# Performance work log

Measured on AMD Instinct MI355X. Metric: run time of the kernel, lower is better.

Reference implementation:

```python
"""One inference step (prompt group + sample group, same weights) of a YOCO-style hybrid decoder trunk.

Layer pattern (DEPTH=2): layer 0 = RMSNorm -> short gated convolution mixer -> residual, RMSNorm -> SwiGLU -> residual;
layer 1 = RMSNorm -> native sparse attention (compressed / selected / sliding-window branches, sigmoid-gated) -> residual,
RMSNorm -> SwiGLU -> residual; final RMSNorm. The NSA layer reads ONE shared K/V set (all three branches) projected
from the residual stream leaving the last short-conv layer (after its FFN). No positional encoding in attention (NoPE).

Inputs:
  x_prompt (BATCH, SEQ, D_MODEL), x_sample (DEC_BATCH, DEC_SEQ, D_MODEL)
  cache_cmp_kv, cache_slc_kv (N_POOL, PAGE_SIZE, 2, N_KV_HEADS, HEAD_DIM): paged raw K/V rows (k=0, v=1) of the
      compressed and selected branches, N_POOL = DEC_BATCH*N_PAGES + DEC_BATCH*N_PAGES//4
  state_win_kv (DEC_BATCH, min(WINDOW, PAST_LEN), 2, N_KV_HEADS, HEAD_DIM): last window-branch K/V rows
  state_conv (N_A, DEC_BATCH, CONV_W-1, D_CONV): last conv-input rows of each short-conv layer
  page_table (DEC_BATCH, N_PAGES) int32, then the weights.
Returns (y_prompt, y_sample, conv_p, conv_s, cmp_p, cmp_s, slc_p, slc_s, win_p, win_s):
  y_prompt (BATCH, SEQ, D_MODEL); y_sample (DEC_BATCH, DEC_SEQ, D_MODEL)
  conv_p (N_A, BATCH, CONV_W-1, D_CONV); conv_s (N_A, DEC_BATCH, CONV_W-1, D_CONV)
  cmp_p, slc_p (BATCH, SEQ, 2, N_KV_HEADS, HEAD_DIM): new rows; cmp_s, slc_s (DEC_BATCH, DEC_SEQ, 2, N_KV_HEADS, HEAD_DIM)
  win_p (BATCH, min(WINDOW, SEQ), 2, N_KV_HEADS, HEAD_DIM); win_s (DEC_BATCH, min(WINDOW, PAST_LEN+DEC_SEQ), 2, N_KV_HEADS, HEAD_DIM)
"""
import jax, jax.numpy as jnp
from jax import lax

D_MODEL = 1024
BATCH = 2
SEQ = 8192
DEPTH = 2
DEC_BATCH = 128
DEC_SEQ = 8
PAST_LEN = 2048
PAGE_SIZE = 128

N_A = DEPTH // 2
N_B = DEPTH - N_A
D_CONV = D_MODEL
CONV_W = 3
N_HEADS = 16
HEAD_DIM = D_MODEL // N_HEADS
N_KV_HEADS = 4
GROUP = N_HEADS // N_KV_HEADS
CMP_BLK = 32
CMP_STRIDE = 16
CMP_RATIO = CMP_BLK // CMP_STRIDE
CMP_HID = HEAD_DIM
SEL_BLK = 64
TOP_N = 16
WINDOW = 512
Q_BLK = 64
D_FF = ((8 * D_MODEL // 3 + 255) // 256) * 256
RMS_EPS = 1e-6
BIG = 1e9
NEG = -1e30


def rmsnorm(x, w):
    xf = x.astype(jnp.float32)
    y = xf * lax.rsqrt(jnp.mean(xf * xf, axis=-1, keepdims=True) + RMS_EPS)
    return (y * w.astype(jnp.float32)).astype(x.dtype)


def swiglu(x, w_in, w_out):
    g, u = jnp.split(x @ w_in, 2, axis=-1)
    return (jax.nn.silu(g) * u) @ w_out


def short_conv_mixer(xn, w_in, conv_w, w_out, prefix):
    b, c, u = jnp.split(xn @ w_in, 3, axis=-1)
    v = c * u
    vp = jnp.concatenate([prefix.astype(v.dtype), v], axis=1)
    T = v.shape[1]
    conv = conv_w[0] * vp[:, 0:T]
    for j in range(1, CONV_W):
        conv = conv + conv_w[j] * vp[:, j:j + T]
    return (b * conv) @ w_out, vp[:, -(CONV_W - 1):]


def masked_softmax(s, mask):
    s = jnp.where(mask, s, NEG)
    m = jnp.max(s, axis=-1, keepdims=True)
    e = jnp.where(mask, jnp.exp(s - m), 0.0)
    return e / jnp.maximum(jnp.sum(e, axis=-1, keepdims=True), 1e-30)


def shared_kv(h, kv_norm_w, kv_w):
    N, T, _ = h.shape
    return (rmsnorm(h, kv_norm_w) @ kv_w).reshape(N, T, 3, 2, N_KV_HEADS, HEAD_DIM)


def compress(kv, cmp_pe, cmp_w1, cmp_w2):
    N, L = kv.shape[:2]
    kv = jnp.pad(kv, ((0, 0), (0, (-L) % CMP_STRIDE), (0, 0), (0, 0), (0, 0)))
    C = kv.shape[1] // CMP_STRIDE
    NC = C - CMP_RATIO + 1
    chunks = kv.reshape(N, C, CMP_STRIDE, 2, N_KV_HEADS, HEAD_DIM)
    w1 = cmp_w1.reshape(2, CMP_RATIO, CMP_STRIDE, HEAD_DIM, CMP_HID)
    part = jnp.einsum('ncjkgd,krjdh->rnckgh', chunks, w1)
    pre = part[0, :, 0:NC]
    for r in range(1, CMP_RATIO):
        pre = pre + part[r, :, r:r + NC]
    pe_bias = jnp.einsum('kjd,kjdh->kh', cmp_pe, cmp_w1)
    hid = jax.nn.silu(pre + pe_bias[:, None, :])
    out = jnp.einsum('nckgh,khe->nckge', hid, cmp_w2)
    ends = jnp.arange(NC) * CMP_STRIDE + CMP_BLK - 1
    return out, ends


def sel_blocks(kv):
    N, L = kv.shape[:2]
    kv = jnp.pad(kv, ((0, 0), (0, (-L) % SEL_BLK), (0, 0), (0, 0), (0, 0)))
    kv = kv.reshape(N, -1, SEL_BLK, 2, N_KV_HEADS, HEAD_DIM)
    return jnp.moveaxis(kv, 4, 1)


def query_side(xn, w_in):
    N, T, _ = xn.shape
    proj = xn @ w_in
    q = proj[..., :N_HEADS * HEAD_DIM].reshape(N, T, N_KV_HEADS, GROUP, HEAD_DIM) * (HEAD_DIM ** -0.5)
    g = jax.nn.sigmoid(proj[..., N_HEADS * HEAD_DIM:].astype(jnp.float32)).astype(xn.dtype)
    return q, g.reshape(N, T, N_KV_HEADS, GROUP, 3)


def nsa_block(q, g, q_pos, kvc, cmp_end, kvs, kvw, kw_pos):
    N, T = q.shape[:2]
    s_c = jnp.einsum('ntgrd,ncgd->ntgrc', q, kvc[:, :, 0]).astype(jnp.float32)
    mask_c = (cmp_end[None, :] <= q_pos[:, None])[None, :, None, None, :]
    p_c = masked_softmax(s_c, mask_c)
    o_c = jnp.einsum('ntgrc,ncgd->ntgrd', p_c.astype(kvc.dtype), kvc[:, :, 1])
    NC = kvc.shape[1]
    NSEL = kvs.shape[2]
    c_start = jnp.arange(NC) * CMP_STRIDE
    s_start = jnp.arange(NSEL) * SEL_BLK
    overlap = jnp.clip(jnp.minimum(c_start[:, None] + CMP_BLK, s_start[None, :] + SEL_BLK)
                       - jnp.maximum(c_start[:, None], s_start[None, :]), 0, None)
    agg = overlap.astype(jnp.float32) / CMP_STRIDE
    imp = jnp.einsum('ntgrc,cj->ntgj', p_c, agg)
    valid = s_start[None, :] <= q_pos[:, None]
    cur = (q_pos // SEL_BLK)[:, None]
    j = jnp.arange(NSEL)[None, :]
    forced = (j == 0) | (j == cur) | (j == cur - 1)
    score = jnp.where((valid & forced)[None, :, None, :], BIG,
                      jnp.where(valid[None, :, None, :], imp, -BIG))
    _, idx = lax.top_k(score, min(TOP_N, NSEL))
    K = idx.shape[-1]
    n_ix = jnp.arange(N)[:, None, None, None]
    g_ix = jnp.arange(N_KV_HEADS)[None, None, :, None]
    sel = kvs[n_ix, g_ix, idx]
    sel = sel.reshape(N, T, N_KV_HEADS, K * SEL_BLK, 2, HEAD_DIM)
    tok = (idx[..., None] * SEL_BLK + jnp.arange(SEL_BLK)).reshape(N, T, N_KV_HEADS, K * SEL_BLK)
    mask_s = (tok <= q_pos[None, :, None, None])[:, :, :, None, :]
    s_s = jnp.einsum('ntgrd,ntgkd->ntgrk', q, sel[..., 0, :]).astype(jnp.float32)
    p_s = masked_softmax(s_s, mask_s)
    o_s = jnp.einsum('ntgrk,ntgkd->ntgrd', p_s.astype(sel.dtype), sel[..., 1, :])
    s_w = jnp.einsum('ntgrd,nkgd->ntgrk', q, kvw[:, :, 0]).astype(jnp.float32)
    mask_w = ((kw_pos[None, :] <= q_pos[:, None]) & (kw_pos[None, :] >= q_pos[:, None] - WINDOW)
              & (kw_pos[None, :] >= 0))[None, :, None, None, :]
    p_w = masked_softmax(s_w, mask_w)
    o_w = jnp.einsum('ntgrk,nkgd->ntgrd', p_w.astype(kvw.dtype), kvw[:, :, 1])
    return g[..., 0:1] * o_c + g[..., 1:2] * o_s + g[..., 2:3] * o_w


def nsa_prompt(xn, w_in, w_out, ctx):
    kvc, cmp_end, kvs, kvw = ctx
    N, T, _ = xn.shape
    q, g = query_side(xn, w_in)
    nb = T // Q_BLK
    kvw_pad = jnp.pad(kvw, ((0, 0), (WINDOW, 0), (0, 0), (0, 0), (0, 0)))

    def block(args):
        qb, gb, start = args
        q_pos = start + jnp.arange(Q_BLK)
        kw = lax.dynamic_slice_in_dim(kvw_pad, start, WINDOW + Q_BLK, axis=1)
        kw_pos = start - WINDOW + jnp.arange(WINDOW + Q_BLK)
        return nsa_block(qb, gb, q_pos, kvc, cmp_end, kvs, kw, kw_pos)

    def to_blocks(a):
        return a.reshape(N, nb, Q_BLK, *a.shape[2:]).swapaxes(0, 1)

    o = lax.map(block, (to_blocks(q), to_blocks(g), jnp.arange(nb) * Q_BLK))
    o = o.swapaxes(0, 1).reshape(N, T, N_HEADS * HEAD_DIM)
    return o @ w_out


def nsa_sample(xn, w_in, w_out, ctx):
    kvc, cmp_end, kvs, kvw, kw_pos = ctx
    N, T, _ = xn.shape
    q, g = query_side(xn, w_in)

    def step(args):
        qt, gt, pos = args
        return nsa_block(qt[:, None], gt[:, None], pos[None], kvc, cmp_end, kvs, kvw, kw_pos)[:, 0]

    o = lax.map(step, (q.swapaxes(0, 1), g.swapaxes(0, 1), PAST_LEN + jnp.arange(T)))
    o = o.swapaxes(0, 1).reshape(N, T, N_HEADS * HEAD_DIM)
    return o @ w_out


def prompt_kv_side(h, kv_norm_w, kv_w, cmp_pe, cmp_w1, cmp_w2):
    kv = shared_kv(h, kv_norm_w, kv_w)
    kvc, ends = compress(kv[:, :, 0], cmp_pe, cmp_w1, cmp_w2)
    kvs = sel_blocks(kv[:, :, 1])
    kvw = kv[:, :, 2]
    keep = min(WINDOW, h.shape[1])
    return (kvc, ends, kvs, kvw), (kv[:, :, 0], kv[:, :, 1], kvw[:, -keep:])


def sample_kv_side(h, cache_cmp_kv, cache_slc_kv, state_win_kv, page_table, kv_norm_w, kv_w, cmp_pe, cmp_w1, cmp_w2):
    N, T, _ = h.shape
    kv = shared_kv(h, kv_norm_w, kv_w)

    def past(pool):
        return pool[page_table].reshape(N, -1, 2, N_KV_HEADS, HEAD_DIM)

    full_cmp = jnp.concatenate([past(cache_cmp_kv), kv[:, :, 0]], axis=1)
    full_slc = jnp.concatenate([past(cache_slc_kv), kv[:, :, 1]], axis=1)
    kvc, ends = compress(full_cmp, cmp_pe, cmp_w1, cmp_w2)
    kvs = sel_blocks(full_slc)
    win = jnp.concatenate([state_win_kv, kv[:, :, 2]], axis=1)
    w_len = state_win_kv.shape[1]
    kw_pos = PAST_LEN - w_len + jnp.arange(w_len + T)
    keep = min(WINDOW, PAST_LEN + T)
    return (kvc, ends, kvs, win, kw_pos), (kv[:, :, 0], kv[:, :, 1], win[:, -keep:])


def trunk(x, conv_prefix, kv_side, nsa_mixer, norm_w, final_norm_w, a_in_w, a_conv_w, a_out_w,
          b_in_w, b_out_w, ffn_in_w, ffn_out_w):
    h = x
    conv_states = []
    ctx, kv_rows = None, None
    for l in range(DEPTH):
        xn = rmsnorm(h, norm_w[l, 0])
        if l < N_A:
            y, st = short_conv_mixer(xn, a_in_w[l], a_conv_w[l], a_out_w[l], conv_prefix[l])
            conv_states.append(st)
        else:
            if l == N_A:
                ctx, kv_rows = kv_side(h)
            y = nsa_mixer(xn, b_in_w[l - N_A], b_out_w[l - N_A], ctx)
        h = h + y
        h = h + swiglu(rmsnorm(h, norm_w[l, 1]), ffn_in_w[l], ffn_out_w[l])
    return rmsnorm(h, final_norm_w), jnp.stack(conv_states), kv_rows


def setup_inputs(seed: int = 0) -> dict:
    key = jax.random.key(seed)
    ks = jax.random.split(key, 24)
    f32 = jnp.float32

    def nrm(k, shape, scale):
        return jax.random.normal(k, shape, f32) * scale

    n_pages = PAST_LEN // PAGE_SIZE
    n_used = DEC_BATCH * n_pages
    n_pool = n_used + max(1, n_used // 4)
    page_table = jax.random.permutation(ks[0], n_pool)[:n_used].reshape(DEC_BATCH, n_pages).astype(jnp.int32)
    kv_row = (2, N_KV_HEADS, HEAD_DIM)
    qg = N_HEADS * HEAD_DIM + 3 * N_HEADS
    return {
        'x_prompt': nrm(ks[1], (BATCH, SEQ, D_MODEL), 1.0),
        'x_sample': nrm(ks[2], (DEC_BATCH, DEC_SEQ, D_MODEL), 1.0),
        'cache_cmp_kv': nrm(ks[3], (n_pool, PAGE_SIZE) + kv_row, 1.0),
        'cache_slc_kv': nrm(ks[4], (n_pool, PAGE_SIZE) + kv_row, 1.0),
        'state_win_kv': nrm(ks[5], (DEC_BATCH, min(WINDOW, PAST_LEN)) + kv_row, 1.0),
        'state_conv': nrm(ks[6], (N_A, DEC_BATCH, CONV_W - 1, D_CONV), 1.0),
        'page_table': page_table,
        'norm_w': 1.0 + nrm(ks[7], (DEPTH, 2, D_MODEL), 0.02),
        'final_norm_w': 1.0 + nrm(ks[8], (D_MODEL,), 0.02),
        'a_in_w': nrm(ks[9], (N_A, D_MODEL, 3 * D_CONV), D_MODEL ** -0.5),
        'a_conv_w': nrm(ks[10], (N_A, CONV_W, D_CONV), CONV_W ** -0.5),
        'a_out_w': nrm(ks[11], (N_A, D_CONV, D_MODEL), D_CONV ** -0.5),
        'b_in_w': nrm(ks[12], (N_B, D_MODEL, qg), D_MODEL ** -0.5),
        'b_out_w': nrm(ks[13], (N_B, N_HEADS * HEAD_DIM, D_MODEL), (N_HEADS * HEAD_DIM) ** -0.5),
        'kv_norm_w': 1.0 + nrm(ks[14], (D_MODEL,), 0.02),
        'kv_w': nrm(ks[15], (D_MODEL, 3 * 2 * N_KV_HEADS * HEAD_DIM), D_MODEL ** -0.5),
        'cmp_pe': nrm(ks[16], (2, CMP_BLK, HEAD_DIM), 0.1),
        'cmp_w1': nrm(ks[17], (2, CMP_BLK, HEAD_DIM, CMP_HID), (CMP_BLK * HEAD_DIM) ** -0.5),
        'cmp_w2': nrm(ks[18], (2, CMP_HID, HEAD_DIM), CMP_HID ** -0.5),
        'ffn_in_w': nrm(ks[19], (DEPTH, D_MODEL, 2 * D_FF), D_MODEL ** -0.5),
        'ffn_out_w': nrm(ks[20], (DEPTH, D_FF, D_MODEL), D_FF ** -0.5),
    }


def reference(x_prompt, x_sample, cache_cmp_kv, cache_slc_kv, state_win_kv, state_conv, page_table,
              norm_w, final_norm_w, a_in_w, a_conv_w, a_out_w, b_in_w, b_out_w, kv_norm_w, kv_w,
              cmp_pe, cmp_w1, cmp_w2, ffn_in_w, ffn_out_w):
    conv_zero = jnp.zeros((N_A, x_prompt.shape[0], CONV_W - 1, D_CONV), x_prompt.dtype)
    y_prompt, conv_p, kv_rows_p = trunk(
        x_prompt, conv_zero,
        lambda h: prompt_kv_side(h, kv_norm_w, kv_w, cmp_pe, cmp_w1, cmp_w2),
        nsa_prompt, norm_w, final_norm_w, a_in_w, a_conv_w, a_out_w, b_in_w, b_out_w, ffn_in_w, ffn_out_w)
    y_sample, conv_s, kv_rows_s = trunk(
        x_sample, state_conv,
        lambda h: sample_kv_side(h, cache_cmp_kv, cache_slc_kv, state_win_kv, page_table,
                                 kv_norm_w, kv_w, cmp_pe, cmp_w1, cmp_w2),
        nsa_sample, norm_w, final_norm_w, a_in_w, a_conv_w, a_out_w, b_in_w, b_out_w, ffn_in_w, ffn_out_w)
    cmp_p, slc_p, win_p = kv_rows_p
    cmp_s, slc_s, win_s = kv_rows_s
    return (y_prompt, y_sample, conv_p, conv_s, cmp_p, cmp_s, slc_p, slc_s, win_p, win_s)
```

## Files before the change

### kernel.hip

```cpp
#include <hip/hip_runtime.h>
#include <cstdio>
#include <cstdint>
namespace pg8 {
#define PG8_LAS __attribute__((address_space(3)))
typedef unsigned short bf16_t;
typedef short bf16x8 __attribute__((ext_vector_type(8)));
typedef float f32x4 __attribute__((ext_vector_type(4)));
typedef unsigned u32x4 __attribute__((ext_vector_type(4)));
constexpr int BM = 256, BK = 64, HALF = 128, HTB = HALF * BK * 2  , STAGE_BYTES = 8 * HTB, NXCD = 8, WGM = 8;

__host__ __device__ __forceinline__ int lds_byte(int r, int c) { const int st = (r >> 4) * 2 + (c >> 5), rr = r & 15, cc = c & 31, ob = rr * 64 + cc * 2; return st * 1024 + (ob ^ (((ob >> 9) & 1) << 5)); }
__host__ __device__ __forceinline__ void stage_rc(int b, int& R, int& C) { const int st = b / 1024, sb = b % 1024, swz = sb ^ (((sb >> 9) & 1) << 5); R = (st >> 1) * 16 + swz / 64; C = (st & 1) * 32 + (swz % 64) / 2; }
__host__ __device__ __forceinline__ int perm32(int rho) { const int n = rho >> 4, i = rho & 15; return 8 * (i >> 2) + 4 * n + (i & 3); }

struct Unit { int pm, pn; };
struct Gemm { const bf16_t* A; const bf16_t* Bt; int M, N, K; };

struct StaticOrder {
    int nM, nN, nwg, G, c;
    __host__ __device__ void init(int M, int N, int G_, int c_) { nM = M / BM; nN = N / BM; nwg = nM * nN; G = G_; c = c_; }
    __host__ __device__ bool next(int i, Unit& u) const {
        const long L = (long)i * G + c; if (L >= nwg) return false;
        int wgid = (int)L; { const int q = nwg / NXCD, r = nwg % NXCD, xcd = wgid % NXCD, off = wgid / NXCD; wgid = (xcd < r ? xcd * (q + 1) : r * (q + 1) + (xcd - r) * q) + off; }
        const int nig = WGM * nN, gid = wgid / nig, fm = gid * WGM, gsz = (nM - fm) < WGM ? (nM - fm) : WGM;
        u.pm = fm + ((wgid % nig) % gsz); u.pn = (wgid % nig) / gsz; return true;
    }
    __device__ __forceinline__ void a_ready(const Unit&) const {}
    __device__ __forceinline__ void done(const Unit&) const {}
};

__device__ __forceinline__ unsigned cvt_pk_bf16(float lo, float hi) { unsigned r; asm volatile("v_cvt_pk_bf16_f32 %0, %1, %2" : "=v"(r) : "v"(lo), "v"(hi)); return r; }
constexpr int E_MP = 16384;
constexpr float E_EPS = 1e-6f;
__device__ __forceinline__ float row_rstd16(const float* ssqp, int row, int fq) {
    const f32x4 p = *(const f32x4*)(ssqp + (size_t)row * 16 + fq * 4);
    float s = (p[0] + p[1]) + (p[2] + p[3]); s += __shfl_xor(s, 16); s += __shfl_xor(s, 32);
    return __builtin_amdgcn_rsqf(s * (1.0f / 1024.0f) + E_EPS);
}
__device__ __forceinline__ u32x4 pack8(const f32x4 a, const f32x4 b) { u32x4 w; w.x = cvt_pk_bf16(a[0], a[1]); w.y = cvt_pk_bf16(a[2], a[3]); w.z = cvt_pk_bf16(b[0], b[1]); w.w = cvt_pk_bf16(b[2], b[3]); return w; }

struct EpiAin {
    static constexpr bool PERM = true, AFTER_DRAIN = false;
    bf16_t* VB; bf16_t* BB; const float* rstd;
    __device__ __forceinline__ void operator()(const f32x4 (&acc)[2][2][4][2], const Unit& u, int wr, int wc, int fr, int fq) const {
        const int row0 = u.pm * BM + wr * 64 + fr;
        if (u.pn < 8) {
            const int ch = u.pn * 128 + wc * 32 + 8 * fq;
#pragma unroll
            for (int ai = 0; ai < 2; ++ai)
#pragma unroll
                for (int m = 0; m < 4; ++m) { const int row = row0 + ai * HALF + m * 16; const float r = rstd[row], r2 = r * r;
                    const f32x4 v0 = acc[ai][0][m][0] * acc[ai][1][m][0] * r2, v1 = acc[ai][0][m][1] * acc[ai][1][m][1] * r2;
                    *(u32x4*)(VB + (size_t)row * 1024 + ch) = pack8(v0, v1); }
        } else {
            const int ch = (u.pn - 8) * 256 + wc * 32 + 8 * fq;
#pragma unroll
            for (int ai = 0; ai < 2; ++ai)
#pragma unroll
                for (int m = 0; m < 4; ++m) { const int row = row0 + ai * HALF + m * 16; const float r = rstd[row];
#pragma unroll
                    for (int bj = 0; bj < 2; ++bj) *(u32x4*)(BB + (size_t)row * 1024 + ch + bj * HALF) = pack8(acc[ai][bj][m][0] * r, acc[ai][bj][m][1] * r); }
        }
    }
};
struct EpiRes {
    static constexpr bool PERM = true, AFTER_DRAIN = false;
    const bf16_t* base; bf16_t* HB; float* ssqp;
    __device__ __forceinline__ void operator()(const f32x4 (&acc)[2][2][4][2], const Unit& u, int wr, int wc, int fr, int fq) const {
        const int row0 = u.pm * BM + wr * 64 + fr, col0 = u.pn * BM + wc * 32 + 8 * fq;
#pragma unroll
        for (int ai = 0; ai < 2; ++ai)
#pragma unroll
            for (int m = 0; m < 4; ++m) { const int row = row0 + ai * HALF + m * 16; const size_t off = (size_t)row * 1024 + col0; float ss = 0.f;
#pragma unroll
                for (int bj = 0; bj < 2; ++bj) { const u32x4 bw = *(const u32x4*)(base + off + bj * HALF);
                    f32x4 h0, h1;
                    h0[0] = __builtin_bit_cast(float, bw.x << 16) + acc[ai][bj][m][0][0]; h0[1] = __builtin_bit_cast(float, bw.x & 0xffff0000u) + acc[ai][bj][m][0][1];
                    h0[2] = __builtin_bit_cast(float, bw.y << 16) + acc[ai][bj][m][0][2]; h0[3] = __builtin_bit_cast(float, bw.y & 0xffff0000u) + acc[ai][bj][m][0][3];
                    h1[0] = __builtin_bit_cast(float, bw.z << 16) + acc[ai][bj][m][1][0]; h1[1] = __builtin_bit_cast(float, bw.z & 0xffff0000u) + acc[ai][bj][m][1][1];
                    h1[2] = __builtin_bit_cast(float, bw.w << 16) + acc[ai][bj][m][1][2]; h1[3] = __builtin_bit_cast(float, bw.w & 0xffff0000u) + acc[ai][bj][m][1][3];
                    const u32x4 o = pack8(h0, h1); *(u32x4*)(HB + off + bj * HALF) = o;
                    if (ssqp) { const float r0 = __builtin_bit_cast(float, o.x << 16), r1 = __builtin_bit_cast(float, o.x & 0xffff0000u), r2 = __builtin_bit_cast(float, o.y << 16), r3 = __builtin_bit_cast(float, o.y & 0xffff0000u),
                                            r4 = __builtin_bit_cast(float, o.z << 16), r5 = __builtin_bit_cast(float, o.z & 0xffff0000u), r6 = __builtin_bit_cast(float, o.w << 16), r7 = __builtin_bit_cast(float, o.w & 0xffff0000u);
                        ss += (r0 * r0 + r1 * r1) + (r2 * r2 + r3 * r3) + (r4 * r4 + r5 * r5) + (r6 * r6 + r7 * r7); } }
                if (ssqp) { ss += __shfl_xor(ss, 16); ss += __shfl_xor(ss, 32); if (fq == 0) ssqp[(size_t)row * 16 + u.pn * 4 + wc] = ss; }
                if (m & 1) asm volatile("" ::: "memory"); }
    }
};
struct EpiFfn {
    static constexpr bool PERM = true, AFTER_DRAIN = false;
    bf16_t* ACT; const float* ssqp;
    __device__ __forceinline__ void operator()(const f32x4 (&acc)[2][2][4][2], const Unit& u, int wr, int wc, int fr, int fq) const {
        const int row0 = u.pm * BM + wr * 64 + fr, ch = u.pn * 128 + wc * 32 + 8 * fq;
#pragma unroll
        for (int ai = 0; ai < 2; ++ai)
#pragma unroll
            for (int m = 0; m < 4; ++m) { const int row = row0 + ai * HALF + m * 16; const float r = row_rstd16(ssqp, row, fq);
                f32x4 o[2];
#pragma unroll
                for (int n = 0; n < 2; ++n)
#pragma unroll
                    for (int e = 0; e < 4; ++e) { const float g = acc[ai][0][m][n][e] * r, up = acc[ai][1][m][n][e] * r;
                        o[n][e] = g * up * __builtin_amdgcn_rcpf(1.0f + __builtin_amdgcn_exp2f(g * -1.4426950408889634f)); }
                *(u32x4*)(ACT + (size_t)row * 2816 + ch) = pack8(o[0], o[1]); }
    }
};
struct EpiKvq {
    static constexpr bool PERM = true, AFTER_DRAIN = false;
    bf16_t* KVB; bf16_t* QB; float* GT; const float* ssqp;
    float *cmp_p, *cmp_s, *slc_p, *slc_s, *win_p, *win_s;
    __device__ __forceinline__ void operator()(const f32x4 (&acc)[2][2][4][2], const Unit& u, int wr, int wc, int fr, int fq) const {
        const int row0 = u.pm * BM + wr * 64 + fr, cw = wc * 32 + 8 * fq;
#pragma unroll
        for (int ai = 0; ai < 2; ++ai)
#pragma unroll
            for (int m = 0; m < 4; ++m) { const int row = row0 + ai * HALF + m * 16; const float r = row_rstd16(ssqp, row, fq);
                if (u.pn < 6) {
                    const int br = u.pn >> 1; float* orow = nullptr;
                    if (row < E_MP) { if (br == 0) orow = cmp_p + (size_t)row * 512; else if (br == 1) orow = slc_p + (size_t)row * 512;
                        else { const int t = row & 8191; if (t >= 7680) orow = win_p + ((size_t)(row >> 13) * 512 + (t - 7680)) * 512; } }
                    else { const int rs = row - E_MP; if (br == 0) orow = cmp_s + (size_t)rs * 512; else if (br == 1) orow = slc_s + (size_t)rs * 512;
                        else orow = win_s + ((size_t)(rs >> 3) * 512 + 504 + (rs & 7)) * 512; }
#pragma unroll
                    for (int bj = 0; bj < 2; ++bj) { const int col = u.pn * BM + bj * HALF + cw; const f32x4 a = acc[ai][bj][m][0] * r, b = acc[ai][bj][m][1] * r;
                        *(u32x4*)(KVB + (size_t)row * 1536 + col) = pack8(a, b);
                        if (orow) { *(f32x4*)(orow + (col & 511)) = a; *(f32x4*)(orow + (col & 511) + 4) = b; } }
                } else if (u.pn < 10) {
#pragma unroll
                    for (int bj = 0; bj < 2; ++bj) { const int col = (u.pn - 6) * BM + bj * HALF + cw;
                        *(u32x4*)(QB + (size_t)row * 1024 + col) = pack8(acc[ai][0 + bj][m][0] * r, acc[ai][0 + bj][m][1] * r); }
                } else {
                    if (cw < 48) {
                        f32x4 s0, s1;
#pragma unroll
                        for (int e = 0; e < 4; ++e) { s0[e] = __builtin_amdgcn_rcpf(1.0f + __builtin_amdgcn_exp2f(acc[ai][0][m][0][e] * r * -1.4426950408889634f));
                                                      s1[e] = __builtin_amdgcn_rcpf(1.0f + __builtin_amdgcn_exp2f(acc[ai][0][m][1][e] * r * -1.4426950408889634f)); }
                        *(f32x4*)(GT + (size_t)row * 48 + cw) = s0; *(f32x4*)(GT + (size_t)row * 48 + cw + 4) = s1; }
                }
            }
    }
};

struct SubOrder {
    int pm0, nM, nwg, Gs, cl;
    __host__ __device__ void init(int pm0_, int nM_, int nN_, int Gs_, int cl_) { pm0 = pm0_; nM = nM_; nwg = nM_ * nN_; Gs = Gs_; cl = cl_; }
    __host__ __device__ bool next(int i, Unit& u) const { if (cl < 0 || cl >= Gs) return false; const int L = i * Gs + cl; if (L >= nwg) return false; u.pm = pm0 + L % nM; u.pn = L / nM; return true; }
    __device__ __forceinline__ void a_ready(const Unit&) const {}
    __device__ __forceinline__ void done(const Unit&) const {}
};
template <class Epi, class Sched, bool ALIGN_EPI = false, bool SP2 = false>
__device__ __forceinline__ void gemm_phase(PG8_LAS unsigned char* lds, const Gemm g, const Sched& S, const Epi& E) {
    const int tid = threadIdx.x, wid = __builtin_amdgcn_readfirstlane(tid >> 6), lane = tid & 63, wr = wid >> 2, wc = wid & 3, fr = lane & 15, fq = lane >> 4;
    const int K = g.K, nt = K / BK;
    unsigned voffA[2], voffB[2];
#pragma unroll
    for (int i = 0; i < 2; ++i) { int R, C; stage_rc(tid * 16 + i * 8192, R, C); const int Rb = Epi::PERM ? ((R & ~31) + perm32(R & 31)) : R;
        voffA[i] = (unsigned)(R * K + C) * 2u; voffB[i] = (unsigned)(Rb * K + C) * 2u; }
    const size_t kstep = (size_t)(BK * 2);
    const size_t hstep = (size_t)HALF * K * 2;
    const size_t tstep = 2 * hstep;
    const unsigned ldsw = (unsigned)wid * 1024u;
    const int aoff = lds_byte(wr * 64 + fr, fq * 8), boff = lds_byte(wc * 32 + fr, fq * 8);
#define PG8_SA(b, h) (((b) * 2 + (h)) * HTB)
#define PG8_SB(b, h) ((4 + (b) * 2 + (h)) * HTB)
#define PG8_STAGE(bufoff, gbase, voff) do { _Pragma("unroll") for (int _i = 0; _i < 2; ++_i) \
        __builtin_amdgcn_global_load_lds((const unsigned*)((const char*)(gbase) + (voff)[_i]), (PG8_LAS unsigned*)(lds + (bufoff) + ldsw + _i * 8192), 16, 0, 0); } while (0)
#define PG8_LDA(dst, b, h) do { _Pragma("unroll") for (int m = 0; m < 4; ++m) _Pragma("unroll") for (int k = 0; k < 2; ++k) dst[m][k] = *(const PG8_LAS bf16x8*)(lds + PG8_SA(b, h) + aoff + m * 2048 + k * 1024); } while (0)
#define PG8_LDB(dst, b, h) do { _Pragma("unroll") for (int n = 0; n < 2; ++n) _Pragma("unroll") for (int k = 0; k < 2; ++k) dst[n][k] = *(const PG8_LAS bf16x8*)(lds + PG8_SB(b, h) + boff + n * 2048 + k * 1024); } while (0)
#define PG8_MMA(ai, bj, At, Bt) do { __builtin_amdgcn_s_setprio(1); _Pragma("unroll") for (int m = 0; m < 4; ++m) _Pragma("unroll") for (int n = 0; n < 2; ++n) _Pragma("unroll") for (int k = 0; k < 2; ++k) \
        acc[ai][bj][m][n] = __builtin_amdgcn_mfma_f32_16x16x32_bf16(Bt[n][k], At[m][k], acc[ai][bj][m][n], 0, 0, 0); __builtin_amdgcn_s_setprio(0); } while (0)
#define PG8_WAIT_V(n) asm volatile("s_waitcnt vmcnt(" #n ")" ::: "memory")
#define PG8_WAIT_L(n) asm volatile("s_waitcnt lgkmcnt(" #n ")" ::: "memory")
#define PG8_BAR __builtin_amdgcn_s_barrier()
#define PG8_SCHED __builtin_amdgcn_sched_barrier(0)
    Unit cur, nxt; int ui = 0;
    if (!S.next(0, cur)) return;
    f32x4 acc[2][2][4][2];
#pragma unroll
    for (int a = 0; a < 2; ++a)
#pragma unroll
        for (int b = 0; b < 2; ++b)
#pragma unroll
            for (int m = 0; m < 4; ++m)
#pragma unroll
                for (int n = 0; n < 2; ++n) acc[a][b][m][n] = (f32x4){0.f, 0.f, 0.f, 0.f};
    bf16x8 At[4][2], B0[2][2], B1[2][2];
    const char* cA = (const char*)g.A + (size_t)cur.pm * tstep; const char* cB = (const char*)g.Bt + (size_t)cur.pn * tstep;
    S.a_ready(cur);
    if constexpr (SP2) {
        PG8_STAGE(PG8_SB(0, 0), cB, voffB); PG8_STAGE(PG8_SB(0, 1), cB + hstep, voffB); PG8_STAGE(PG8_SA(0, 0), cA, voffA); PG8_STAGE(PG8_SA(0, 1), cA + hstep, voffA);
        if (wr == 1) PG8_BAR;
        PG8_WAIT_V(2); PG8_BAR;
        PG8_STAGE(PG8_SB(1, 0), cB + kstep, voffB); PG8_STAGE(PG8_SA(1, 0), cA + kstep, voffA); PG8_STAGE(PG8_SB(1, 1), cB + hstep + kstep, voffB);
        PG8_WAIT_V(6); PG8_BAR;
    } else {
        PG8_STAGE(PG8_SB(0, 0), cB, voffB); PG8_STAGE(PG8_SA(0, 0), cA, voffA); PG8_STAGE(PG8_SB(0, 1), cB + hstep, voffB); PG8_STAGE(PG8_SA(0, 1), cA + hstep, voffA);
        if (wr == 1) PG8_BAR;
        PG8_WAIT_V(4); PG8_BAR;
        PG8_STAGE(PG8_SB(1, 0), cB + kstep, voffB); PG8_STAGE(PG8_SA(1, 0), cA + kstep, voffA); PG8_STAGE(PG8_SB(1, 1), cB + hstep + kstep, voffB);
        PG8_WAIT_V(6); PG8_BAR;
    }
    for (;;) {
        const bool has_next = S.next(ui + 1, nxt);
        const char* nA = has_next ? (const char*)g.A + (size_t)nxt.pm * tstep : cA; const char* nB = has_next ? (const char*)g.Bt + (size_t)nxt.pn * tstep : cB;
        for (int t = 0; t < nt; t += 2) {
            const bool last = (t == nt - 2);
            const char* a1 = cA + (size_t)(t + 1) * kstep;
            const char* a2 = last ? nA : cA + (size_t)(t + 2) * kstep; const char* b2 = last ? nB : cB + (size_t)(t + 2) * kstep;
            const char* a3 = a2 + kstep; const char* b3 = b2 + kstep;
            if (last && has_next) S.a_ready(nxt);
            if constexpr (SP2) {
            PG8_LDB(B0, 0, 0); PG8_LDB(B1, 0, 1); PG8_SCHED; PG8_LDA(At, 0, 0); PG8_STAGE(PG8_SA(1, 1), a1 + hstep, voffA);
            PG8_WAIT_V(8); PG8_WAIT_L(0); PG8_BAR; PG8_MMA(0, 0, At, B0); PG8_MMA(0, 1, At, B1); PG8_BAR; PG8_SCHED;
            PG8_LDA(At, 0, 1); PG8_STAGE(PG8_SB(0, 0), b2, voffB); PG8_STAGE(PG8_SB(0, 1), b2 + hstep, voffB); PG8_STAGE(PG8_SA(0, 0), a2, voffA);
            PG8_WAIT_V(8); PG8_WAIT_L(0); PG8_BAR; PG8_MMA(1, 0, At, B0); PG8_MMA(1, 1, At, B1); PG8_BAR; PG8_SCHED;
            PG8_LDB(B0, 1, 0); PG8_LDB(B1, 1, 1); PG8_SCHED; PG8_LDA(At, 1, 0); PG8_STAGE(PG8_SA(0, 1), a2 + hstep, voffA);
            PG8_WAIT_V(8); PG8_WAIT_L(0); PG8_BAR; PG8_MMA(0, 0, At, B0); PG8_MMA(0, 1, At, B1); PG8_BAR; PG8_SCHED;
            PG8_LDA(At, 1, 1); PG8_STAGE(PG8_SB(1, 0), b3, voffB); PG8_STAGE(PG8_SB(1, 1), b3 + hstep, voffB); PG8_STAGE(PG8_SA(1, 0), a3, voffA);
            PG8_WAIT_V(8); PG8_WAIT_L(0); PG8_BAR; PG8_MMA(1, 0, At, B0); PG8_MMA(1, 1, At, B1); PG8_BAR; PG8_SCHED;
            } else {
            PG8_LDB(B0, 0, 0); PG8_SCHED; PG8_LDA(At, 0, 0); PG8_STAGE(PG8_SA(1, 1), a1 + hstep, voffA);
            PG8_WAIT_L(8); PG8_BAR; PG8_WAIT_L(0); PG8_MMA(0, 0, At, B0); PG8_BAR; PG8_SCHED;
            PG8_LDB(B1, 0, 1); PG8_STAGE(PG8_SB(0, 0), b2, voffB);
            PG8_BAR; PG8_WAIT_L(0); PG8_MMA(0, 1, At, B1); PG8_BAR;
            PG8_LDA(At, 0, 1); PG8_STAGE(PG8_SA(0, 0), a2, voffA);
            PG8_BAR; PG8_WAIT_L(0); PG8_MMA(1, 0, At, B0); PG8_BAR; PG8_SCHED;
            PG8_STAGE(PG8_SB(0, 1), b2 + hstep, voffB);
            PG8_WAIT_V(6); PG8_BAR; PG8_MMA(1, 1, At, B1); PG8_BAR;
            PG8_LDB(B0, 1, 0); PG8_SCHED; PG8_LDA(At, 1, 0); PG8_STAGE(PG8_SA(0, 1), a2 + hstep, voffA);
            PG8_WAIT_L(8); PG8_BAR; PG8_WAIT_L(0); PG8_MMA(0, 0, At, B0); PG8_BAR; PG8_SCHED;
            PG8_LDB(B1, 1, 1); PG8_STAGE(PG8_SB(1, 0), b3, voffB);
            PG8_BAR; PG8_WAIT_L(0); PG8_MMA(0, 1, At, B1); PG8_BAR;
            PG8_LDA(At, 1, 1); PG8_STAGE(PG8_SA(1, 0), a3, voffA);
            PG8_BAR; PG8_WAIT_L(0); PG8_MMA(1, 0, At, B0); PG8_BAR; PG8_SCHED;
            PG8_STAGE(PG8_SB(1, 1), b3 + hstep, voffB);
            PG8_WAIT_V(6); PG8_BAR; PG8_MMA(1, 1, At, B1); PG8_BAR;
            }
        }
        if constexpr (ALIGN_EPI) { if (wr == 0) PG8_BAR; }
        if constexpr (!Epi::AFTER_DRAIN) { E(acc, cur, wr, wc, fr, fq); S.done(cur); }
        if (!has_next) break;
#pragma unroll
        for (int a = 0; a < 2; ++a)
#pragma unroll
            for (int b = 0; b < 2; ++b)
#pragma unroll
                for (int m = 0; m < 4; ++m)
#pragma unroll
                    for (int n = 0; n < 2; ++n) acc[a][b][m][n] = (f32x4){0.f, 0.f, 0.f, 0.f};
        cur = nxt; cA = nA; cB = nB; ++ui;
        if constexpr (ALIGN_EPI) { if (wr == 1) PG8_BAR; }
    }
    PG8_WAIT_V(0);
    if constexpr (!ALIGN_EPI) { if (wr == 0) PG8_BAR; }
    PG8_BAR;
    if constexpr (Epi::AFTER_DRAIN) { E.fused(acc, cur, wr, wc, fr, fq, lds, wid, lane); S.done(cur); }
#undef PG8_SA
#undef PG8_SB
#undef PG8_STAGE
#undef PG8_LDA
#undef PG8_LDB
#undef PG8_MMA
#undef PG8_WAIT_V
#undef PG8_WAIT_L
#undef PG8_BAR
#undef PG8_SCHED
}
}
#ifndef PG8_SP2
#define PG8_SP2 true
#endif
#ifndef PG8_ALIGN
#define PG8_ALIGN true
#endif
constexpr int NWAVES = 8;
constexpr int DM = 1024, TP = 8192, NBP = 2, MP = NBP * TP, NBS = 128, TS = 8, MS = NBS * TS, MT = MP + MS;
constexpr int DFF = 2816, NFF = 2 * DFF, NAIN = 3 * DM, NKVQ = 2816, NKV = 1536, PAST = 2048, NPAGE = 16, PAGE = 128;
constexpr int NCP = 511, NCS = 127;
constexpr float RMS_EPS = 1e-6f;
constexpr float QSCALE = 0.125f * 1.4426950408889634f;
constexpr size_t O_YP = 0, O_YS = O_YP + (size_t)MP * DM, O_CONVP = O_YS + (size_t)MS * DM, O_CONVS = O_CONVP + 2 * 2 * DM, O_CMPP = O_CONVS + (size_t)NBS * 2 * DM,
                 O_CMPS = O_CMPP + (size_t)MP * 512, O_SLCP = O_CMPS + (size_t)MS * 512, O_SLCS = O_SLCP + (size_t)MP * 512, O_WINP = O_SLCS + (size_t)MS * 512,
                 O_WINS = O_WINP + (size_t)NBP * 512 * 512, O_END = O_WINS + (size_t)NBS * 512 * 512;
static_assert(O_END == 69996544, "output size");
constexpr size_t MiB = 1u << 20;
constexpr size_t WS_CTL = 0, CTL_ZERO_BYTES = 1 * MiB;
constexpr size_t WS_WAIN = 2 * MiB, WS_WAOUT = 8 * MiB, WS_WFIN0 = 10 * MiB, WS_WFIN1 = 21 * MiB, WS_WFOUT0 = 32 * MiB, WS_WFOUT1 = 38 * MiB, WS_WKVQ = 44 * MiB, WS_WBOUT = 50 * MiB,
                 WS_W1T = 52 * MiB, WS_W2T = 53 * MiB, WS_PEB = 53 * MiB + 65536, WS_RSTD0 = 54 * MiB, WS_SSQ = 55 * MiB  , WS_GT = 60 * MiB  ,
                 WS_KCP = 64 * MiB  , WS_KCS = 65 * MiB  , WS_SELS = 82 * MiB,
                 WS_XB = 96 * MiB, WS_BB = 132 * MiB, WS_VB = 168 * MiB, WS_Z = 204 * MiB, WS_H = 240 * MiB, WS_HB = 312 * MiB, WS_ACT = 348 * MiB, WS_KVB = 444 * MiB, WS_QB = 496 * MiB, WS_O = 532 * MiB, WS_OTG = 568 * MiB  , WS_END = 600 * MiB;
static_assert(WS_XB + (size_t)MT * DM * 2 <= WS_BB && WS_H + (size_t)MT * DM * 4 <= WS_HB && WS_ACT + (size_t)MT * DFF * 2 <= WS_KVB && WS_KVB + (size_t)MT * NKV * 2 <= WS_QB && WS_O + (size_t)MT * DM * 2 <= WS_OTG, "ws map");
static_assert(WS_SSQ + 4 * (size_t)MT * 16 * 4 <= WS_GT && WS_GT + (size_t)MT * 48 * 4 <= WS_KCP && WS_KCS + (size_t)NBS * 128 * 512 * 2 <= WS_SELS, "ws map 2");
constexpr int CW_TMO = 0, CW_CODE = 1, CW_Q8 = 64, CW_BAR = 4096;
constexpr int RING_OFF = 0, RING_BYTES = 155648, LDSCTL_OFF = RING_BYTES, MISC_OFF = LDSCTL_OFF + 320, LDS_BYTES = 159744;

#define GAS __attribute__((address_space(1)))
#define LAS __attribute__((address_space(3)))
typedef unsigned short bf16;
typedef unsigned v4u __attribute__((ext_vector_type(4)));
typedef unsigned v2u __attribute__((ext_vector_type(2)));
typedef float f32x4 __attribute__((ext_vector_type(4)));
typedef short bf16x8 __attribute__((ext_vector_type(8)));
typedef GAS unsigned gu32;
#define RLX_AGENT __ATOMIC_RELAXED, __HIP_MEMORY_SCOPE_AGENT
#define LDS_WAIT() asm volatile("s_waitcnt lgkmcnt(0)" ::: "memory")
#define VM_WAIT() asm volatile("s_waitcnt vmcnt(0)" ::: "memory")
__device__ __forceinline__ unsigned f2bf(float f) { unsigned u = __builtin_bit_cast(unsigned, f); return (u + 0x7fffu + ((u >> 16) & 1u)) >> 16; }
__device__ __forceinline__ unsigned pk2(float lo, float hi) { return f2bf(lo) | (f2bf(hi) << 16); }
__device__ __forceinline__ float bf2f(unsigned h) { return __builtin_bit_cast(float, h << 16); }
#define XB_TMO      128
#define XB_XCNT(j)  (256  + 64 * (j))
#define XB_XSUB(j)  (1280 + 64 * (j))
#define XB_XGEN(j)  (2304 + 64 * (j))
#define XB_TOP      3328
#define XB_TOPGEN   3392
#define XCD_BAR_WORDS 3456
#define XB_SPIN_CAP (1u << 18)

__device__ __forceinline__ unsigned xb_ld(unsigned* p)              { return __hip_atomic_load(p, __ATOMIC_RELAXED, __HIP_MEMORY_SCOPE_AGENT); }
__device__ __forceinline__ unsigned xb_add(unsigned* p, unsigned v) { return __hip_atomic_fetch_add(p, v, __ATOMIC_RELAXED, __HIP_MEMORY_SCOPE_AGENT); }
__device__ __forceinline__ unsigned xb_xcc_id() { return (unsigned)__builtin_amdgcn_s_getreg((3 << 11) | 20) & 0xFu; }
#define XB_SPIN(cond, bar) do { unsigned _sp = 0; while (cond) { __builtin_amdgcn_s_sleep(1); \
    if ((++_sp & 255u) == 0u) { if (xb_ld(&(bar)[XB_TMO])) break; if (_sp > XB_SPIN_CAP) { atomicAdd(&(bar)[XB_TMO], 1u); break; } } } } while (0)

struct XcdBarrier {
    unsigned* bar; unsigned x;
    volatile LAS unsigned* st;
};

__device__ __forceinline__ XcdBarrier xcd_barrier_post(unsigned* bar, volatile LAS unsigned* st) {
    XcdBarrier b; b.bar = bar; b.x = xb_xcc_id(); b.st = st;
    if (threadIdx.x == 0) (void)xb_add(&bar[XB_XCNT(b.x)], 1u);
    return b;
}
__device__ __forceinline__ void xcd_barrier_complete(unsigned* bar, unsigned x, unsigned& nloc, unsigned& nx) {
    const unsigned G = gridDim.x * gridDim.y * gridDim.z;
    unsigned sum, cnt, mine, sp = 0u;
    for (;;) {
        sum = 0u; cnt = 0u; mine = 0u;
#pragma unroll
        for (unsigned j = 0; j < 16; ++j) { const unsigned c = xb_ld(&bar[XB_XCNT(j)]); sum += c; cnt += (c > 0u) ? 1u : 0u; mine = (j == x) ? c : mine; }
        if (sum == G) break;
        __builtin_amdgcn_s_sleep(1);
        if ((++sp & 255u) == 0u) { if (xb_ld(&bar[XB_TMO])) break; if (sp > XB_SPIN_CAP) { atomicAdd(&bar[XB_TMO], 1u); break; } }
    }
    nloc = mine > 0u ? mine : 1u; nx = cnt > 0u ? cnt : 1u;
}

__device__ __forceinline__ void xcd_barrier(const XcdBarrier& b) {
    asm volatile("s_waitcnt vmcnt(0)" ::: "memory");
    __syncthreads();
    if (threadIdx.x == 0) {
        unsigned* bar = b.bar;
        __builtin_amdgcn_s_waitcnt(0);
        unsigned nloc = b.st[0], nx = b.st[1];
        if (nloc == 0u) { xcd_barrier_complete(bar, b.x, nloc, nx); b.st[0] = nloc; b.st[1] = nx; }
        const unsigned old = xb_add(&bar[XB_XSUB(b.x)], 1u);
        const unsigned gen = old / nloc;
        if (old + 1u == (gen + 1u) * nloc) {
            __builtin_amdgcn_fence(__ATOMIC_RELEASE, "agent");
            asm volatile("s_waitcnt vmcnt(0)" ::: "memory");
            const unsigned og = xb_add(&bar[XB_TOP], 1u);
            const unsigned tg = og / nx;
            if (og + 1u == (tg + 1u) * nx) xb_add(&bar[XB_TOPGEN], 1u);
            else XB_SPIN(xb_ld(&bar[XB_TOPGEN]) == tg, bar);
            __builtin_amdgcn_fence(__ATOMIC_ACQUIRE, "agent");
            xb_add(&bar[XB_XGEN(b.x)], 1u);
            asm volatile("s_waitcnt vmcnt(0)" ::: "memory");
        } else {
            XB_SPIN(xb_ld(&bar[XB_XGEN(b.x)]) == gen, bar);
            __builtin_amdgcn_fence(__ATOMIC_ACQUIRE, "agent");
            asm volatile("s_waitcnt vmcnt(0)" ::: "memory");
        }
    }
    __syncthreads();
}

struct Args { const float* in[21]; float* out; unsigned char* ws; int ph_lo, ph_hi; };
struct Frame {
    LAS unsigned char* lds; volatile LAS unsigned* MISC; gu32* ctl;
    int tid, lane, wave, vcu, G;
};
__device__ __forceinline__ float wave_sum(float v) {
#pragma unroll
    for (int o = 1; o < 64; o <<= 1) v += __shfl_xor(v, o);
    return v;
}
__device__ __forceinline__ void tr_item(const float* src, int ldsrc, int scol, int nvalid, const float* kscale, float cscale, bf16* dst, int K, int n0, int k0, LAS float* scr, int lane) {
#pragma unroll 8
    for (int i = 0; i < 32; ++i) { const int kk = 2 * i + (lane >> 5), c = lane & 31;
        float v = 0.f; if (c < nvalid) { v = src[(size_t)(k0 + kk) * ldsrc + scol + c] * cscale; if (kscale) v *= kscale[k0 + kk]; }
        scr[kk * 33 + c] = v; }
    LDS_WAIT(); asm volatile("" ::: "memory");
    const int c = lane & 7;
#pragma unroll
    for (int j = 0; j < 4; ++j) { const int n = (lane >> 3) + 8 * j; const LAS float* s = scr + (8 * c) * 33 + n;
        v4u o; o.x = pk2(s[0 * 33], s[1 * 33]); o.y = pk2(s[2 * 33], s[3 * 33]); o.z = pk2(s[4 * 33], s[5 * 33]); o.w = pk2(s[6 * 33], s[7 * 33]);
        *(GAS v4u*)(dst + (size_t)(n0 + n) * K + k0 + 8 * c) = o; }
    LDS_WAIT(); asm volatile("" ::: "memory");
}
enum { I_XP = 0, I_XS, I_CCMP, I_CSLC, I_SWIN, I_SCONV, I_PT, I_NORMW, I_FNORMW, I_AIN, I_ACONV, I_AOUT, I_BIN, I_BOUT, I_KVNORM, I_KVW, I_PE, I_W1, I_W2, I_FIN, I_FOUT };

__device__ __forceinline__ void p0_prologue(Frame& F, const Args& A) {
    unsigned char* ws = A.ws;
    LAS float* scr = (LAS float*)(F.lds + RING_OFF + F.wave * 16384);
    const int gw = F.vcu * NWAVES + F.wave, NGW = F.G * NWAVES;
    const float* normw = A.in[I_NORMW];
    constexpr int IT_AIN = (NAIN / 32) * (DM / 64), IT_SQ = (DM / 32) * (DM / 64), IT_FIN = (NFF / 32) * (DM / 64), IT_FOUT = (DM / 32) * (DFF / 64), IT_KVQ = (NKVQ / 32) * (DM / 64),
                  IT_W1 = 2 * (64 / 32) * (2048 / 64), IT_W2 = 2 * 2;
    constexpr int NITEMS = IT_AIN + 2 * IT_SQ + 2 * IT_FIN + 2 * IT_FOUT + IT_KVQ + IT_W1 + IT_W2;
    for (int it = gw; it < NITEMS; it += NGW) {
        int r = it;
        if (r < IT_AIN) { const int ng = r / 16, kb = r % 16, n0 = ng * 32, pn = n0 >> 8, w = n0 & 255;
            const int scol = pn < 8 ? (w < 128 ? 1024 + pn * 128 + w : 2048 + pn * 128 + (w - 128)) : (pn - 8) * 256 + w;
            tr_item(A.in[I_AIN], NAIN, scol, 32, normw, 1.f, (bf16*)(ws + WS_WAIN), DM, n0, kb * 64, scr, F.lane); continue; } r -= IT_AIN;
        if (r < IT_SQ) { const int ng = r / 16, kb = r % 16; tr_item(A.in[I_AOUT], DM, ng * 32, 32, nullptr, 1.f, (bf16*)(ws + WS_WAOUT), DM, ng * 32, kb * 64, scr, F.lane); continue; } r -= IT_SQ;
        if (r < IT_SQ) { const int ng = r / 16, kb = r % 16; tr_item(A.in[I_BOUT], DM, ng * 32, 32, nullptr, 1.f, (bf16*)(ws + WS_WBOUT), DM, ng * 32, kb * 64, scr, F.lane); continue; } r -= IT_SQ;
        if (r < 2 * IT_FIN) { const int l = r / IT_FIN, q = r % IT_FIN, ng = q / 16, kb = q % 16, n0 = ng * 32, pn = n0 >> 8, w = n0 & 255;
            const int scol = w < 128 ? pn * 128 + w : DFF + pn * 128 + (w - 128);
            tr_item(A.in[I_FIN] + (size_t)l * DM * NFF, NFF, scol, 32, normw + (l * 2 + 1) * DM, 1.f, (bf16*)(ws + (l ? WS_WFIN1 : WS_WFIN0)), DM, n0, kb * 64, scr, F.lane); continue; } r -= 2 * IT_FIN;
        if (r < 2 * IT_FOUT) { const int l = r / IT_FOUT, q = r % IT_FOUT, ng = q / 44, kb = q % 44;
            tr_item(A.in[I_FOUT] + (size_t)l * DFF * DM, DM, ng * 32, 32, nullptr, 1.f, (bf16*)(ws + (l ? WS_WFOUT1 : WS_WFOUT0)), DFF, ng * 32, kb * 64, scr, F.lane); continue; } r -= 2 * IT_FOUT;
        if (r < IT_KVQ) { const int ng = r / 16, kb = r % 16, n0 = ng * 32; bf16* dst = (bf16*)(ws + WS_WKVQ);
            if (n0 < NKV) tr_item(A.in[I_KVW], NKV, n0, 32, A.in[I_KVNORM], 1.f, dst, DM, n0, kb * 64, scr, F.lane);
            else if (n0 < NKV + 1024) tr_item(A.in[I_BIN], 1072, n0 - NKV, 32, normw + 2 * DM, QSCALE, dst, DM, n0, kb * 64, scr, F.lane);
            else { const int g0 = n0 - (NKV + 1024); const int nv = g0 >= 48 ? 0 : (48 - g0 < 32 ? 48 - g0 : 32);
                tr_item(A.in[I_BIN], 1072, 1024 + (nv ? g0 : 0), nv, normw + 2 * DM, 1.f, dst, DM, n0, kb * 64, scr, F.lane); }
            continue; } r -= IT_KVQ;
        if (r < IT_W1) { const int k = r / 64, q = r % 64, ng = q / 32, kb = q % 32;
            tr_item(A.in[I_W1] + (size_t)k * 2048 * 64, 64, ng * 32, 32, nullptr, 1.f, (bf16*)(ws + WS_W1T) + (size_t)k * 64 * 2048, 2048, ng * 32, kb * 64, scr, F.lane); continue; } r -= IT_W1;
        { const int k = r / 2, ng = r % 2;
            tr_item(A.in[I_W2] + (size_t)k * 64 * 64, 64, ng * 32, 32, nullptr, 1.f, (bf16*)(ws + WS_W2T) + (size_t)k * 64 * 64, 64, ng * 32, 0, scr, F.lane); }
    }
    for (int o = gw; o < 128; o += NGW) { const int k = o >> 6, h = o & 63; const float* pe = A.in[I_PE] + (size_t)k * 2048; const float* w1 = A.in[I_W1] + (size_t)k * 2048 * 64 + h;
        float s = 0.f; for (int i = F.lane; i < 2048; i += 64) s += pe[i] * w1[(size_t)i * 64];
        s = wave_sum(s); if (F.lane == 0) ((float*)(ws + WS_PEB))[o] = s; }
    for (int m = gw; m < MT; m += NGW) {
        const float* xrow = m < MP ? A.in[I_XP] + (size_t)m * DM : A.in[I_XS] + (size_t)(m - MP) * DM;
        const GAS f32x4* xr = (const GAS f32x4*)xrow + F.lane; f32x4 v[4]; float s = 0.f;
#pragma unroll
        for (int j = 0; j < 4; ++j) { v[j] = xr[64 * j]; s += (v[j].x * v[j].x + v[j].y * v[j].y) + (v[j].z * v[j].z + v[j].w * v[j].w); }
        s = wave_sum(s);
        GAS v2u* o8 = (GAS v2u*)((bf16*)(ws + WS_XB) + (size_t)m * DM) + F.lane;
#pragma unroll
        for (int j = 0; j < 4; ++j) { v2u w; w.x = pk2(v[j].x, v[j].y); w.y = pk2(v[j].z, v[j].w); o8[64 * j] = w; }
        if (F.lane == 0) ((float*)(ws + WS_RSTD0))[m] = __builtin_amdgcn_rsqf(s * (1.0f / DM) + RMS_EPS);
    }
}
__device__ __forceinline__ void p_wincopy(Frame& F, const Args& A, int cu_lo, int cu_cnt) {
    const int cu = (int)blockIdx.x - cu_lo; if (cu < 0 || cu >= cu_cnt) return;
    const GAS f32x4* src = (const GAS f32x4*)A.in[I_SWIN]; GAS f32x4* dst = (GAS f32x4*)(A.out + O_WINS);
    const size_t per = (size_t)504 * 128, total = (size_t)NBS * per; const size_t gt = (size_t)cu * 512 + F.tid, GT_ = (size_t)cu_cnt * 512;
    for (size_t i = gt; i < total; i += 4 * GT_) { f32x4 v[4];
#pragma unroll
        for (int j = 0; j < 4; ++j) { const size_t ii = i + j * GT_; if (ii < total) { const size_t n = ii / per, rem = ii % per; v[j] = __builtin_nontemporal_load(src + n * (512 * 128) + 8 * 128 + rem); } }
#pragma unroll
        for (int j = 0; j < 4; ++j) { const size_t ii = i + j * GT_; if (ii < total) { const size_t n = ii / per, rem = ii % per; __builtin_nontemporal_store(v[j], dst + n * (512 * 128) + rem); } } }
}
__device__ __forceinline__ void p2_conv(Frame& F, const Args& A, int row_lo, int row_hi, int cu_lo, int cu_cnt) {
    unsigned char* ws = A.ws; const bf16* VB = (const bf16*)(ws + WS_VB); const bf16* BB = (const bf16*)(ws + WS_BB); bf16* Z = (bf16*)(ws + WS_Z);
    const float* cw = A.in[I_ACONV]; const float* sc = A.in[I_SCONV];
    const int cu = (int)blockIdx.x - cu_lo; if (cu < 0 || cu >= cu_cnt) return;
    const size_t gt = (size_t)cu * 512 + F.tid, GT_ = (size_t)cu_cnt * 512, total = (size_t)(row_hi - row_lo) * 128;
    for (size_t i = gt; i < total; i += GT_) {
        const int row = row_lo + (int)(i >> 7), c8 = (int)(i & 127) * 8; int t, tlen; const float* pre = nullptr;
        if (row < MP) { t = row & (TP - 1); tlen = TP; } else { const int rs = row - MP; t = rs & 7; tlen = TS; pre = sc + (size_t)(rs >> 3) * 2 * DM; }
        const v4u vb = *(const GAS v4u*)(BB + (size_t)row * DM + c8), v2 = *(const GAS v4u*)(VB + (size_t)row * DM + c8);
        float f1[8], f0[8];
        if (t >= 1) { const v4u q = *(const GAS v4u*)(VB + (size_t)(row - 1) * DM + c8);
#pragma unroll
            for (int e = 0; e < 4; ++e) { f1[2 * e] = bf2f(q[e] & 0xffffu); f1[2 * e + 1] = bf2f(q[e] >> 16); } }
        else {
#pragma unroll
            for (int e = 0; e < 8; ++e) f1[e] = pre ? pre[DM + c8 + e] : 0.f; }
        if (t >= 2) { const v4u q = *(const GAS v4u*)(VB + (size_t)(row - 2) * DM + c8);
#pragma unroll
            for (int e = 0; e < 4; ++e) { f0[2 * e] = bf2f(q[e] & 0xffffu); f0[2 * e + 1] = bf2f(q[e] >> 16); } }
        else {
#pragma unroll
            for (int e = 0; e < 8; ++e) f0[e] = pre ? pre[(size_t)t * DM + c8 + e] : 0.f; }
        float z[8], vv[8];
#pragma unroll
        for (int e = 0; e < 4; ++e) { vv[2 * e] = bf2f(v2[e] & 0xffffu); vv[2 * e + 1] = bf2f(v2[e] >> 16); }
#pragma unroll
        for (int e = 0; e < 8; ++e) { const float b = bf2f((vb[e >> 1] >> ((e & 1) * 16)) & 0xffffu);
            z[e] = b * (cw[c8 + e] * f0[e] + cw[DM + c8 + e] * f1[e] + cw[2 * DM + c8 + e] * vv[e]); }
        v4u o; o.x = pk2(z[0], z[1]); o.y = pk2(z[2], z[3]); o.z = pk2(z[4], z[5]); o.w = pk2(z[6], z[7]);
        *(GAS v4u*)(Z + (size_t)row * DM + c8) = o;
        if (t >= tlen - 2) { float* dst = row < MP ? A.out + O_CONVP + ((size_t)(row >> 13) * 2 + (t - (tlen - 2))) * DM + c8
                                                  : A.out + O_CONVS + ((size_t)((row - MP) >> 3) * 2 + (t - (tlen - 2))) * DM + c8;
#pragma unroll
            for (int e = 0; e < 8; ++e) dst[e] = vv[e]; }
    }
}
__device__ __forceinline__ void p_final(Frame& F, const Args& A, int row_lo, int row_hi, int cu_lo, int cu_cnt) {
    const bf16* HB = (const bf16*)(A.ws + WS_HB); const GAS f32x4* fw = (const GAS f32x4*)A.in[I_FNORMW];
    const int cu = (int)blockIdx.x - cu_lo; if (cu < 0 || cu >= cu_cnt) return;
    const int gw = cu * NWAVES + F.wave, NGW = cu_cnt * NWAVES;
    f32x4 w[4];
#pragma unroll
    for (int j = 0; j < 4; ++j) w[j] = fw[4 * F.lane + j];
    for (int m = row_lo + gw; m < row_hi; m += NGW) {
        const GAS v4u* xr = (const GAS v4u*)(HB + (size_t)m * DM) + 2 * F.lane; const v4u a = xr[0], b = xr[1]; f32x4 v[4]; float s = 0.f;
        v[0] = (f32x4){bf2f(a.x & 0xffffu), bf2f(a.x >> 16), bf2f(a.y & 0xffffu), bf2f(a.y >> 16)}; v[1] = (f32x4){bf2f(a.z & 0xffffu), bf2f(a.z >> 16), bf2f(a.w & 0xffffu), bf2f(a.w >> 16)};
        v[2] = (f32x4){bf2f(b.x & 0xffffu), bf2f(b.x >> 16), bf2f(b.y & 0xffffu), bf2f(b.y >> 16)}; v[3] = (f32x4){bf2f(b.z & 0xffffu), bf2f(b.z >> 16), bf2f(b.w & 0xffffu), bf2f(b.w >> 16)};
#pragma unroll
        for (int j = 0; j < 4; ++j) s += (v[j].x * v[j].x + v[j].y * v[j].y) + (v[j].z * v[j].z + v[j].w * v[j].w);
        const float r = __builtin_amdgcn_rsqf(wave_sum(s) * (1.0f / DM) + RMS_EPS);
        GAS f32x4* o = (GAS f32x4*)(A.out + (m < MP ? O_YP + (size_t)m * DM : O_YS + (size_t)(m - MP) * DM)) + 4 * F.lane;
#pragma unroll
        for (int j = 0; j < 4; ++j) o[j] = v[j] * r * w[j];
    }
}
__device__ __forceinline__ void p_zero16(Frame& F, void* p, size_t bytes) {
    GAS v4u* d = (GAS v4u*)p; const size_t n = bytes / 16, gt = (size_t)F.vcu * 512 + F.tid, GT_ = (size_t)F.G * 512;
    for (size_t i = gt; i < n; i += GT_) d[i] = (v4u){0u, 0u, 0u, 0u};
}
constexpr int P7_IMG_BYTES = 144 * 512, P7_HID = 2 * P7_IMG_BYTES, P7_HID_STRIDE = 144;
static_assert(P7_HID + 32 * P7_HID_STRIDE <= RING_BYTES, "compress LDS");
__device__ __forceinline__ int p7_swz(int pos_l, int g, int dchunk) { return pos_l * 512 + g * 128 + ((dchunk ^ ((pos_l >> 4) & 3) ^ ((g >> 1) << 2)) << 4); }
struct P7Unit { int isp, seq, seg; };
__device__ __forceinline__ bool p7_unit(int i, int cu2, int ncu2, P7Unit& U) {
    if (i == 0) { if (cu2 >= NBP * 64) return false; U.isp = 1; U.seq = cu2 >> 6; U.seg = cu2 & 63; return true; }
    const int v = (i - 1) * ncu2 + cu2; if (v >= NBS * NPAGE) return false; U.isp = 0; U.seq = v >> 4; U.seg = v & 15; return true;
}
struct P7Batch { f32x4 a[3], b[3]; };
template <int C0, int NCH> __device__ __forceinline__ void p7_load(P7Batch& R, const P7Unit& U, int k, const Args& A, int tid) {
    asm volatile("" : "+v"(tid));
    const int pos0 = U.seg * 128;
    if (U.isp) { const bf16* KVB = (const bf16*)(A.ws + WS_KVB);
#pragma unroll
        for (int i = 0; i < NCH; ++i) { const int c = tid + (C0 + i) * 512, pos_l = c >> 5, g = (c >> 3) & 3, dc = c & 7, pos = pos0 + pos_l; v4u r = (v4u){0u, 0u, 0u, 0u};
            if (pos < TP) r = *(const GAS v4u*)(KVB + ((size_t)U.seq * TP + pos) * NKV + k * 256 + g * 64 + dc * 8);
            R.a[i] = __builtin_bit_cast(f32x4, r); }
    } else { const int* ptab = (const int*)A.in[I_PT]; const float* cache = A.in[I_CCMP];
        const int pgA = ptab[U.seq * NPAGE + U.seg], pgB = U.seg < 15 ? ptab[U.seq * NPAGE + U.seg + 1] : 0;
#pragma unroll
        for (int i = 0; i < NCH; ++i) { const int c = tid + (C0 + i) * 512, pos_l = c >> 5, g = (c >> 3) & 3, dc = c & 7, pos = pos0 + pos_l;
            R.a[i] = (f32x4){0.f, 0.f, 0.f, 0.f}; R.b[i] = R.a[i];
            if (pos < PAST) { const float* s = cache + ((size_t)(pos_l < 128 ? pgA : pgB) * PAGE + (pos_l & 127)) * 512 + k * 256 + g * 64 + dc * 8; R.a[i] = *(const GAS f32x4*)s; R.b[i] = *(const GAS f32x4*)(s + 4); } }
    }
}
template <int C0, int NCH> __device__ __forceinline__ void p7_store(const P7Batch& R, const P7Unit& U, LAS unsigned char* img, int tid) {
    asm volatile("" : "+v"(tid));
#pragma unroll
    for (int i = 0; i < NCH; ++i) { const int c = tid + (C0 + i) * 512, pos_l = c >> 5, g = (c >> 3) & 3, dc = c & 7; v4u o;
        if (U.isp) o = __builtin_bit_cast(v4u, R.a[i]);
        else { o.x = pg8::cvt_pk_bf16(R.a[i][0], R.a[i][1]); o.y = pg8::cvt_pk_bf16(R.a[i][2], R.a[i][3]); o.z = pg8::cvt_pk_bf16(R.b[i][0], R.b[i][1]); o.w = pg8::cvt_pk_bf16(R.b[i][2], R.b[i][3]); }
        *(LAS v4u*)(img + p7_swz(pos_l, g, dc)) = o; }
}
__device__ __forceinline__ void p7_compress(Frame& F, const Args& A, int mode) {
    unsigned char* ws = A.ws; LAS unsigned char* L = F.lds + RING_OFF; LAS unsigned char* hidp = L + P7_HID;
    const bf16* W1T = (const bf16*)(ws + WS_W1T); const bf16* W2T = (const bf16*)(ws + WS_W2T); const float* PEB = (const float*)(ws + WS_PEB);
    const int lane = F.lane, w = F.wave, tid = F.tid, l15 = lane & 15, lq = lane >> 4;
    const int k = F.vcu & 1, cu2 = F.vcu >> 1, ncu2 = (F.G + 1 - k) >> 1;
    bf16x8 bw[8][4];
#pragma unroll
    for (int kl = 0; kl < 8; ++kl)
#pragma unroll
        for (int nt = 0; nt < 4; ++nt) bw[kl][nt] = *(const GAS bf16x8*)(W1T + ((size_t)(k * 64 + nt * 16 + l15)) * 2048 + (8 * w + kl) * 32 + lq * 8);
    P7Unit U, Un; P7Batch R;
    int ui = mode; bool have = p7_unit(ui, cu2, ncu2, U);
    if (have) { p7_load<0, 3>(R, U, k, A, tid); p7_store<0, 3>(R, U, L, tid); p7_load<3, 3>(R, U, k, A, tid); p7_store<3, 3>(R, U, L, tid); p7_load<6, 3>(R, U, k, A, tid); p7_store<6, 3>(R, U, L, tid); }
    __syncthreads();
    int buf = 0;
    while (have) {
        LAS unsigned char* img = L + buf * P7_IMG_BYTES; LAS unsigned char* nimg = L + (buf ^ 1) * P7_IMG_BYTES; LAS float* red = (LAS float*)img;
        const bool hn = mode == 1 && p7_unit(ui + 1, cu2, ncu2, Un);
        const int ntok = (U.isp ? U.seg == 63 : U.seg == 15) ? 7 : 8;
        f32x4 acc[2][4];
#pragma unroll
        for (int a = 0; a < 2; ++a)
#pragma unroll
            for (int b = 0; b < 4; ++b) acc[a][b] = (f32x4){0.f, 0.f, 0.f, 0.f};
        if (hn) p7_load<0, 3>(R, Un, k, A, tid);
#pragma unroll
        for (int kl = 0; kl < 8; ++kl) { const int ks = 8 * w + kl, j = ks >> 1, dh = ks & 1; bf16x8 afr[2];
            if (kl == 3 && hn) { p7_store<0, 3>(R, Un, nimg, tid); p7_load<3, 3>(R, Un, k, A, tid); }
            if (kl == 6 && hn) { p7_store<3, 3>(R, Un, nimg, tid); p7_load<6, 3>(R, Un, k, A, tid); }
#pragma unroll
            for (int mt = 0; mt < 2; ++mt) { const int tok = mt * 4 + (l15 >> 2), g = l15 & 3, pos_l = 16 * tok + j; afr[mt] = *(const LAS bf16x8*)(img + p7_swz(pos_l, g, dh * 4 + lq)); }
#pragma unroll
            for (int mt = 0; mt < 2; ++mt)
#pragma unroll
                for (int nt = 0; nt < 4; ++nt) acc[mt][nt] = __builtin_amdgcn_mfma_f32_16x16x32_bf16(afr[mt], bw[kl][nt], acc[mt][nt], 0, 0, 0);
        }
        if (hn) p7_store<6, 3>(R, Un, nimg, tid);
        __syncthreads();
#pragma unroll
        for (int mt = 0; mt < 2; ++mt)
#pragma unroll
            for (int nt = 0; nt < 4; ++nt)
#pragma unroll
                for (int rg = 0; rg < 4; ++rg) red[(w * 32 + mt * 16 + 4 * lq + rg) * 64 + nt * 16 + l15] = acc[mt][nt][rg];
        __syncthreads();
        { const int row = tid >> 4, col = (tid & 15) * 4; f32x4 s = *(const LAS f32x4*)(red + row * 64 + col);
#pragma unroll
            for (int ww = 1; ww < 8; ++ww) s += *(const LAS f32x4*)(red + (ww * 32 + row) * 64 + col);
            const f32x4 pb = *(const GAS f32x4*)(PEB + k * 64 + col); float h[4];
#pragma unroll
            for (int e = 0; e < 4; ++e) { const float x = s[e] + pb[e]; h[e] = x * __builtin_amdgcn_rcpf(1.0f + __builtin_amdgcn_exp2f(x * -1.4426950408889634f)); }
            v2u o; o.x = pg8::cvt_pk_bf16(h[0], h[1]); o.y = pg8::cvt_pk_bf16(h[2], h[3]); *(LAS v2u*)(hidp + row * P7_HID_STRIDE + col * 2) = o; }
        __syncthreads();
        { const int mt = w >> 2, nt = w & 3; f32x4 a2 = (f32x4){0.f, 0.f, 0.f, 0.f};
#pragma unroll
            for (int k2 = 0; k2 < 2; ++k2) { const bf16x8 af = *(const LAS bf16x8*)(hidp + (mt * 16 + l15) * P7_HID_STRIDE + k2 * 64 + lq * 16);
                const bf16x8 bf = *(const GAS bf16x8*)(W2T + ((size_t)(k * 64 + nt * 16 + l15)) * 64 + k2 * 32 + lq * 8);
                a2 = __builtin_amdgcn_mfma_f32_16x16x32_bf16(af, bf, a2, 0, 0, 0); }
            const int tok = mt * 4 + lq; bf16* kc = U.isp ? (bf16*)(ws + WS_KCP) + (((size_t)U.seq * 512 + U.seg * 8 + tok) * 2 + k) * 256 : (bf16*)(ws + WS_KCS) + (((size_t)U.seq * 128 + U.seg * 8 + tok) * 2 + k) * 256;
#pragma unroll
            for (int rg = 0; rg < 4; ++rg) kc[rg * 64 + nt * 16 + l15] = (bf16)(tok < ntok ? f2bf(a2[rg]) : 0u); }
        U = Un; have = hn; ++ui; buf ^= 1;
    }
    __syncthreads();
}

constexpr int KT_STRIDE = 144, VT_STRIDE = 160;
constexpr float S_NEG = -1.0e30f, M_INIT = -1000.0f, RESC_THR = 8.0f;
typedef short s16x4 __attribute__((ext_vector_type(4)));
struct AttState { float m[2], l[2]; f32x4 o[2][4]; };
__device__ __forceinline__ void att_init(AttState& st) {
#pragma unroll
    for (int c = 0; c < 2; ++c) { st.m[c] = M_INIT; st.l[c] = 0.f;
#pragma unroll
        for (int d = 0; d < 4; ++d) st.o[c][d] = (f32x4){0.f, 0.f, 0.f, 0.f}; }
}
__device__ __forceinline__ s16x4 tr_read(const LAS unsigned char* p) { return __builtin_bit_cast(s16x4, __builtin_amdgcn_ds_read_tr16_b64_v4i16((LAS s16x4*)p)); }
template <int NKT, int MODE>
__device__ __forceinline__ void wave_block(const LAS unsigned char* kt, const LAS unsigned char* vt, const bf16x8 (&qf)[2][2], AttState& st, const float (&bias)[2], const bool (&act)[2],
                                           bool boundary, const int (&lo)[2], const int (&hi)[2], int lane, LAS float* imp_row0, int imp_blk0, int imp_stride) {
    const int l15 = lane & 15, lq = lane >> 4;
    if (!act[0] && !act[1]) return;
    bf16x8 kf[NKT][2];
#pragma unroll
    for (int t = 0; t < NKT; ++t)
#pragma unroll
        for (int ks = 0; ks < 2; ++ks) kf[t][ks] = *(const LAS bf16x8*)(kt + (t * 16 + l15) * KT_STRIDE + ks * 64 + lq * 16);
    bf16x8 pfr[2][NKT / 2];
#pragma unroll
    for (int c = 0; c < 2; ++c) {
        if (!act[c]) continue;
        const float c0 = bias[c] - st.m[c];
        f32x4 s[NKT];
#pragma unroll
        for (int t = 0; t < NKT; ++t) { s[t] = (f32x4){c0, c0, c0, c0};
            s[t] = __builtin_amdgcn_mfma_f32_16x16x32_bf16(kf[t][0], qf[c][0], s[t], 0, 0, 0);
            s[t] = __builtin_amdgcn_mfma_f32_16x16x32_bf16(kf[t][1], qf[c][1], s[t], 0, 0, 0); }
        if (boundary) { const int l2 = lo[c] - 4 * lq, h2 = hi[c] - 4 * lq;
#pragma unroll
            for (int t = 0; t < NKT; ++t)
#pragma unroll
                for (int r = 0; r < 4; ++r) { const int kk = t * 16 + r; if (kk < l2 || kk > h2) s[t][r] = S_NEG; } }
        float mx = s[0][0];
#pragma unroll
        for (int t = 0; t < NKT; ++t)
#pragma unroll
            for (int r = 0; r < 4; ++r) mx = fmaxf(mx, s[t][r]);
        mx = fmaxf(mx, __shfl_xor(mx, 16)); mx = fmaxf(mx, __shfl_xor(mx, 32));
        if (MODE == 1) {
            const float dl = fmaxf(mx, 0.f), f = __builtin_amdgcn_exp2f(-dl); st.m[c] += dl; float a = 0.f;
#pragma unroll
            for (int t = 0; t < NKT; ++t)
#pragma unroll
                for (int r = 0; r < 4; ++r) a += __builtin_amdgcn_exp2f(s[t][r] - dl);
            st.l[c] = st.l[c] * f + a;
            continue;
        }
        if (MODE == 0) {
            if (__any(mx > RESC_THR)) {
                const float dl = fmaxf(mx, 0.f), f = __builtin_amdgcn_exp2f(-dl); st.m[c] += dl; st.l[c] *= f;
#pragma unroll
                for (int t = 0; t < NKT; ++t) s[t] = s[t] - dl;
#pragma unroll
                for (int r = 0; r < 4; ++r) { const float fr = __shfl(f, 4 * lq + r);
#pragma unroll
                    for (int dt = 0; dt < 4; ++dt) st.o[c][dt][r] *= fr; }
            }
        }
        float a = 0.f;
#pragma unroll
        for (int t = 0; t < NKT; ++t)
#pragma unroll
            for (int r = 0; r < 4; ++r) { s[t][r] = __builtin_amdgcn_exp2f(s[t][r]); a += s[t][r]; }
        if (MODE == 0) st.l[c] += a;
        if (MODE == 2) {
            const float li = st.l[c];
#pragma unroll
            for (int t = 0; t < NKT; ++t) { s[t] = s[t] * li;
                float ia = 2.f * (s[t][0] + s[t][1] + s[t][2]) + s[t][3], ib = s[t][3];
                ia += __shfl_xor(ia, 1); ia += __shfl_xor(ia, 2); ib += __shfl_xor(ib, 1); ib += __shfl_xor(ib, 2);
                if ((l15 & 3) == 0) { LAS float* ir = imp_row0 + (c * 4 + (l15 >> 2)) * imp_stride + imp_blk0 + 4 * t + lq; atomicAdd((float*)ir, ia); atomicAdd((float*)(ir + 1), ib); } }
        }
#pragma unroll
        for (int G = 0; G < NKT / 2; ++G) {
            v4u pw; pw.x = pg8::cvt_pk_bf16(s[2 * G][0], s[2 * G][1]); pw.y = pg8::cvt_pk_bf16(s[2 * G][2], s[2 * G][3]); pw.z = pg8::cvt_pk_bf16(s[2 * G + 1][0], s[2 * G + 1][1]); pw.w = pg8::cvt_pk_bf16(s[2 * G + 1][2], s[2 * G + 1][3]);
            pfr[c][G] = __builtin_bit_cast(bf16x8, pw); }
    }
    if (MODE == 1) return;
    asm volatile("" ::: "memory");
    const LAS unsigned char* vb = vt + (4 * lq + (l15 >> 2)) * VT_STRIDE + (l15 & 3) * 8;
#pragma unroll
    for (int G = 0; G < NKT / 2; ++G) {
        bf16x8 vf[4];
#pragma unroll
        for (int dt = 0; dt < 4; ++dt) { const s16x4 a = tr_read(vb + (32 * G) * VT_STRIDE + dt * 32), b = tr_read(vb + (32 * G + 16) * VT_STRIDE + dt * 32);
            vf[dt] = (bf16x8){a[0], a[1], a[2], a[3], b[0], b[1], b[2], b[3]}; }
#pragma unroll
        for (int c = 0; c < 2; ++c) { if (!act[c]) continue;
#pragma unroll
            for (int dt = 0; dt < 4; ++dt) st.o[c][dt] = __builtin_amdgcn_mfma_f32_16x16x32_bf16(pfr[c][G], vf[dt], st.o[c][dt], 0, 0, 0); }
        asm volatile("" ::: "memory");
    }
}
__device__ __forceinline__ void att_finish(const AttState& st, int c, int lane, float (&linv)[4]) {
    float l = st.l[c]; l += __shfl_xor(l, 16); l += __shfl_xor(l, 32);
    const float li = 1.0f / fmaxf(l, 1e-30f);
#pragma unroll
    for (int r = 0; r < 4; ++r) linv[r] = __shfl(li, 4 * (lane >> 4) + r);
}
__device__ __forceinline__ void select_blocks(float v0, float v1, int cur, int lane, unsigned long long& sel0, unsigned long long& sel1) {
    const unsigned k0 = __float_as_uint(v0), k1 = __float_as_uint(v1);
    const bool e0 = lane >= 1 && lane <= cur - 2, e1 = (lane + 64) <= cur - 2;
    const int nforced = cur >= 2 ? 3 : cur + 1, need = 16 - nforced, nelig = cur - 2 > 0 ? cur - 2 : 0;
    unsigned long long s0 = 1ull, s1 = 0ull;
    if (cur < 64) s0 |= 1ull << cur; else s1 |= 1ull << (cur - 64);
    if (cur >= 1) { if (cur - 1 < 64) s0 |= 1ull << (cur - 1); else s1 |= 1ull << (cur - 65); }
    if (nelig <= need) { s0 |= __ballot(e0); s1 |= __ballot(e1); }
    else {
        unsigned T = 0u;
        for (int bit = 30; bit >= 0; --bit) { const unsigned cand = T | (1u << bit);
            const int cnt = __popcll(__ballot(e0 && k0 >= cand)) + __popcll(__ballot(e1 && k1 >= cand));
            if (cnt >= need) T = cand; }
        const unsigned long long g0 = __ballot(e0 && k0 > T), g1 = __ballot(e1 && k1 > T);
        unsigned long long q0 = __ballot(e0 && k0 == T), q1 = __ballot(e1 && k1 == T);
        int rem = need - (__popcll(g0) + __popcll(g1));
        s0 |= g0; s1 |= g1;
        while (rem > 0 && (q0 | q1)) { if (q0) { const unsigned long long b = q0 & (~q0 + 1ull); s0 |= b; q0 ^= b; } else { const unsigned long long b = q1 & (~q1 + 1ull); s1 |= b; q1 ^= b; } --rem; }
    }
    sel0 = s0; sel1 = s1;
}

__device__ __forceinline__ unsigned pick4(const unsigned (&a)[4], int i) { return i == 0 ? a[0] : i == 1 ? a[1] : i == 2 ? a[2] : a[3]; }
constexpr int P8_GB = 65536, P8_SELB = 2 * P8_GB, P8_IMP = P8_GB  , P8_END = P8_SELB + 64 * 16;
static_assert(P8_END <= RING_BYTES && 64 * 132 * 4 <= P8_GB, "attention LDS");
__device__ __forceinline__ float rowmax4(float x) {
    auto r = __builtin_amdgcn_permlane16_swap(__float_as_uint(x), __float_as_uint(x), false, false); x = fmaxf(__uint_as_float(r[0]), __uint_as_float(r[1]));
    auto q = __builtin_amdgcn_permlane32_swap(__float_as_uint(x), __float_as_uint(x), false, false); return fmaxf(__uint_as_float(q[0]), __uint_as_float(q[1]));
}
__device__ __forceinline__ float rowsum4(float x) {
    auto r = __builtin_amdgcn_permlane16_swap(__float_as_uint(x), __float_as_uint(x), false, false); x = __uint_as_float(r[0]) + __uint_as_float(r[1]);
    auto q = __builtin_amdgcn_permlane32_swap(__float_as_uint(x), __float_as_uint(x), false, false); return __uint_as_float(q[0]) + __uint_as_float(q[1]);
}
struct TileAddr { int kofs[2]; int vofs[4]; };
__device__ __forceinline__ void tile_addr(TileAddr& T, int lane) {
    const int l15 = lane & 15, lq = lane >> 4, qp = l15 >> 2, p = l15 & 3, r7 = ((lq & 1) << 2) | qp;
#pragma unroll
    for (int ks = 0; ks < 2; ++ks) T.kofs[ks] = l15 * 128 + (((ks * 4 + lq) ^ (l15 & 7)) << 4);
#pragma unroll
    for (int dt = 0; dt < 4; ++dt) T.vofs[dt] = (4 * lq + qp) * 128 + (((dt * 2 + (p >> 1)) ^ r7) << 4) + (p & 1) * 8;
}
template <int MODE>
__device__ __forceinline__ void wave_block2(const LAS unsigned char* kt, const LAS unsigned char* vt, const TileAddr& T, const bf16x8 (&qf)[2][2], AttState& st, const float (&bias)[2], const bool (&act)[2],
                                            bool boundary, const int (&lo)[2], const int (&hi)[2], int lane, LAS float* imp_row0, int imp_blk0, int imp_stride) {
    const int l15 = lane & 15, lq = lane >> 4;
    if (!act[0] && !act[1]) return;
    bf16x8 kf[4][2];
#pragma unroll
    for (int t = 0; t < 4; ++t)
#pragma unroll
        for (int ks = 0; ks < 2; ++ks) kf[t][ks] = *(const LAS bf16x8*)(kt + t * 2048 + T.kofs[ks]);
    f32x4 s[2][4];
#pragma unroll
    for (int c = 0; c < 2; ++c) { if (!act[c]) continue;
        const float c0 = bias[c] - st.m[c];
#pragma unroll
        for (int t = 0; t < 4; ++t) { s[c][t] = (f32x4){c0, c0, c0, c0};
            s[c][t] = __builtin_amdgcn_mfma_f32_16x16x32_bf16(kf[t][0], qf[c][0], s[c][t], 0, 0, 0);
            s[c][t] = __builtin_amdgcn_mfma_f32_16x16x32_bf16(kf[t][1], qf[c][1], s[c][t], 0, 0, 0); } }
    bf16x8 vf[2][4];
    if (MODE != 1) {
#pragma unroll
        for (int G = 0; G < 2; ++G)
#pragma unroll
            for (int dt = 0; dt < 4; ++dt) { const s16x4 a = tr_read(vt + G * 4096 + T.vofs[dt]), b = tr_read(vt + G * 4096 + 2048 + T.vofs[dt]);
                vf[G][dt] = (bf16x8){a[0], a[1], a[2], a[3], b[0], b[1], b[2], b[3]}; }
    }
    bf16x8 pfr[2][2];
#pragma unroll
    for (int c = 0; c < 2; ++c) {
        if (!act[c]) continue;
        if (boundary) { const int l2 = lo[c] - 4 * lq, h2 = hi[c] - 4 * lq;
#pragma unroll
            for (int t = 0; t < 4; ++t)
#pragma unroll
                for (int r = 0; r < 4; ++r) { const int kk = t * 16 + r; if (kk < l2 || kk > h2) s[c][t][r] = S_NEG; } }
        float mx = fmaxf(fmaxf(s[c][0][0], s[c][0][1]), fmaxf(s[c][0][2], s[c][0][3]));
#pragma unroll
        for (int t = 1; t < 4; ++t) mx = fmaxf(mx, fmaxf(fmaxf(s[c][t][0], s[c][t][1]), fmaxf(s[c][t][2], s[c][t][3])));
        mx = rowmax4(mx);
        if (MODE == 1) {
            const float dl = fmaxf(mx, 0.f), f = __builtin_amdgcn_exp2f(-dl); st.m[c] += dl; float a = 0.f;
#pragma unroll
            for (int t = 0; t < 4; ++t)
#pragma unroll
                for (int r = 0; r < 4; ++r) a += __builtin_amdgcn_exp2f(s[c][t][r] - dl);
            st.l[c] = st.l[c] * f + a;
            continue;
        }
        if (MODE == 0) {
            if (__any(mx > RESC_THR)) {
                const float dl = fmaxf(mx, 0.f), f = __builtin_amdgcn_exp2f(-dl); st.m[c] += dl; st.l[c] *= f;
#pragma unroll
                for (int t = 0; t < 4; ++t) s[c][t] = s[c][t] - dl;
#pragma unroll
                for (int r = 0; r < 4; ++r) { const float fr = __shfl(f, 4 * lq + r);
#pragma unroll
                    for (int dt = 0; dt < 4; ++dt) st.o[c][dt][r] *= fr; }
            }
        }
        float a = 0.f;
#pragma unroll
        for (int t = 0; t < 4; ++t)
#pragma unroll
            for (int r = 0; r < 4; ++r) { s[c][t][r] = __builtin_amdgcn_exp2f(s[c][t][r]); a += s[c][t][r]; }
        if (MODE == 0) st.l[c] += a;
        if (MODE == 2) {
            const float li = st.l[c];
#pragma unroll
            for (int t = 0; t < 4; ++t) { s[c][t] = s[c][t] * li;
                float ia = 2.f * (s[c][t][0] + s[c][t][1] + s[c][t][2]) + s[c][t][3], ib = s[c][t][3];
                ia += __shfl_xor(ia, 1); ia += __shfl_xor(ia, 2); ib += __shfl_xor(ib, 1); ib += __shfl_xor(ib, 2);
                if ((l15 & 3) == 0) { LAS float* ir = imp_row0 + (c * 4 + (l15 >> 2)) * imp_stride + imp_blk0 + 4 * t + lq; atomicAdd((float*)ir, ia); atomicAdd((float*)(ir + 1), ib); } }
        }
#pragma unroll
        for (int G = 0; G < 2; ++G) {
            v4u pw; pw.x = pg8::cvt_pk_bf16(s[c][2 * G][0], s[c][2 * G][1]); pw.y = pg8::cvt_pk_bf16(s[c][2 * G][2], s[c][2 * G][3]); pw.z = pg8::cvt_pk_bf16(s[c][2 * G + 1][0], s[c][2 * G + 1][1]); pw.w = pg8::cvt_pk_bf16(s[c][2 * G + 1][2], s[c][2 * G + 1][3]);
            pfr[c][G] = __builtin_bit_cast(bf16x8, pw); }
    }
    if (MODE == 1) return;
#pragma unroll
    for (int G = 0; G < 2; ++G)
#pragma unroll
        for (int c = 0; c < 2; ++c) { if (!act[c]) continue;
#pragma unroll
            for (int dt = 0; dt < 4; ++dt) st.o[c][dt] = __builtin_amdgcn_mfma_f32_16x16x32_bf16(pfr[c][G], vf[G][dt], st.o[c][dt], 0, 0, 0); }
}
__device__ __forceinline__ void p8_dma_group(const bf16* kbase, const bf16* vbase, size_t row_stride, int blk0, int nblk, LAS unsigned char* gb, int w, int lane) {
    asm volatile("" : "+v"(lane));
    const size_t loff = (size_t)(8 * w + (lane >> 3)) * row_stride + (((lane & 7) ^ (lane >> 3)) << 3);
#pragma unroll
    for (int i = 0; i < 4; ++i) { const int blk = blk0 + (i < nblk ? i : nblk - 1); const size_t boff = (size_t)blk * 64 * row_stride + loff;
        __builtin_amdgcn_global_load_lds((const unsigned*)(kbase + boff), (LAS unsigned*)(gb + i * 16384 + w * 1024), 16, 0, 0);
        __builtin_amdgcn_global_load_lds((const unsigned*)(vbase + boff), (LAS unsigned*)(gb + i * 16384 + 8192 + w * 1024), 16, 0, 0); }
}
#define P8_WAITV(n) asm volatile("s_waitcnt vmcnt(" #n ")" ::: "memory")
#define P8_BARRIER() do { asm volatile("s_waitcnt lgkmcnt(0)" ::: "memory"); __builtin_amdgcn_s_barrier(); asm volatile("" ::: "memory"); } while (0)

__device__ __forceinline__ void p8_prompt_unit(Frame& F, const Args& A, int b, int qb, int g) {
    unsigned char* ws = A.ws; const bf16* KVB = (const bf16*)(ws + WS_KVB); const bf16* QB = (const bf16*)(ws + WS_QB); const bf16* KCP = (const bf16*)(ws + WS_KCP);
    const float* GT = (const float*)(ws + WS_GT); bf16* O = (bf16*)(ws + WS_O);
    LAS unsigned char* L = F.lds + RING_OFF; LAS float* IMP = (LAS float*)(L + P8_IMP); LAS unsigned* SELB = (LAS unsigned*)(L + P8_SELB);
    const int lane = F.lane, w = F.wave, l15 = lane & 15, lq = lane >> 4;
    const size_t rowbase = (size_t)b * TP + (size_t)qb * 64;
    float* OTG = (float*)(ws + WS_OTG) + ((size_t)F.vcu * NWAVES + w) * 2048 + lane;
    TileAddr T; tile_addr(T, lane);
    bf16x8 qf[2][2];
#pragma unroll
    for (int c = 0; c < 2; ++c)
#pragma unroll
        for (int ks = 0; ks < 2; ++ks) qf[c][ks] = *(const GAS bf16x8*)(QB + (rowbase + 8 * w + 4 * c + (l15 >> 2)) * DM + g * 256 + (l15 & 3) * 64 + ks * 32 + lq * 8);
    int tl[2]; tl[0] = 8 * w + (l15 >> 2); tl[1] = tl[0] + 4;
    for (int i = lane; i < 8 * 132; i += 64) IMP[w * 8 * 132 + i] = 0.f;
    AttState st; const float zb[2] = {0.f, 0.f}; const bool on[2] = {true, true};
    auto combine = [&](int br) {
#pragma unroll
        for (int c = 0; c < 2; ++c) { float linv[4];
            if (br == 0) {
#pragma unroll
                for (int r = 0; r < 4; ++r) linv[r] = 1.f; }
            else { const float li = 1.0f / fmaxf(rowsum4(st.l[c]), 1e-30f);
#pragma unroll
                for (int r = 0; r < 4; ++r) linv[r] = __shfl(li, 4 * lq + r); }
#pragma unroll
            for (int r = 0; r < 4; ++r) { const float gt = GT[(rowbase + 8 * w + 4 * c + lq) * 48 + g * 12 + r * 3 + br] * linv[r];
#pragma unroll
                for (int d = 0; d < 4; ++d) { float* p = OTG + ((c * 4 + d) * 4 + r) * 64; const float v = gt * st.o[c][d][r];
                    if (br == 0) *p = v; else if (br == 1) *p += v;
                    else O[(rowbase + 8 * w + 4 * c + lq) * DM + g * 256 + r * 64 + d * 16 + l15] = (bf16)f2bf(*p + v); } } }
    };
    const int ncv = 4 * qb + 3, ncb = (ncv + 63) >> 6, ncg = (ncb + 3) >> 2;
    const bf16* kc0 = KCP + (size_t)b * 512 * 512 + g * 64;
    int clo[2] = {0, 0}, chi[2];
    att_init(st);
    for (int pass = 0; pass < 2; ++pass) {
        if (pass == 1) {
#pragma unroll
            for (int c = 0; c < 2; ++c) st.l[c] = 1.0f / fmaxf(rowsum4(st.l[c]), 1e-30f); }
        for (int gi = 0; gi < ncg; ++gi) {
            const int nb = ncb - 4 * gi < 4 ? ncb - 4 * gi : 4;
            p8_dma_group(kc0, kc0 + 256, 512, 4 * gi, nb, L, w, lane);
            P8_WAITV(0); P8_BARRIER();
            for (int i = 0; i < nb; ++i) { const int blk = 4 * gi + i;
#pragma unroll
                for (int c = 0; c < 2; ++c) chi[c] = ((qb * 64 + tl[c] - 31) >> 4) - 64 * blk;
                if (pass == 0) wave_block2<1>(L + i * 16384, L + i * 16384 + 8192, T, qf, st, zb, on, true, clo, chi, lane, nullptr, 0, 0);
                else           wave_block2<2>(L + i * 16384, L + i * 16384 + 8192, T, qf, st, zb, on, true, clo, chi, lane, IMP + w * 8 * 132, blk * 16, 132); }
            P8_BARRIER();
        }
    }
    combine(0);
    LDS_WAIT();
    for (int t8 = 0; t8 < 8; ++t8) { const LAS float* ir = IMP + (w * 8 + t8) * 132; unsigned long long s0, s1;
        select_blocks(ir[lane], ir[lane + 64], qb, lane, s0, s1);
        if (lane == 0) { LAS unsigned* sb = SELB + (w * 8 + t8) * 4; sb[0] = (unsigned)s0; sb[1] = (unsigned)(s0 >> 32); sb[2] = (unsigned)s1; sb[3] = (unsigned)(s1 >> 32); } }
    LDS_WAIT();
    unsigned mysel[2][4], usel[2][4];
#pragma unroll
    for (int c = 0; c < 2; ++c)
#pragma unroll
        for (int i = 0; i < 4; ++i) { mysel[c][i] = SELB[tl[c] * 4 + i];
            usel[c][i] = __builtin_amdgcn_readfirstlane(SELB[(8 * w + 4 * c + 0) * 4 + i] | SELB[(8 * w + 4 * c + 1) * 4 + i] | SELB[(8 * w + 4 * c + 2) * 4 + i] | SELB[(8 * w + 4 * c + 3) * 4 + i]); }
    P8_BARRIER();
    {
        att_init(st);
        const bf16* k0 = KVB + (size_t)b * TP * NKV + 512 + g * 64; int lo2[2] = {0, 0}, hi2[2] = {tl[0], tl[1]};
        const int nblk = qb + 1, ng = (nblk + 3) >> 2;
        p8_dma_group(k0, k0 + 256, NKV, 0, nblk < 4 ? nblk : 4, L, w, lane);
        for (int gi = 0; gi < ng; ++gi) {
            LAS unsigned char* gb = L + (gi & 1) * P8_GB;
            if (gi + 1 < ng) { const int n2 = nblk - 4 * (gi + 1); p8_dma_group(k0, k0 + 256, NKV, 4 * (gi + 1), n2 < 4 ? n2 : 4, L + ((gi + 1) & 1) * P8_GB, w, lane); P8_WAITV(8); }
            else P8_WAITV(0);
            P8_BARRIER();
            const int nb = nblk - 4 * gi < 4 ? nblk - 4 * gi : 4;
            for (int i = 0; i < nb; ++i) { const int jb = 4 * gi + i; float bias[2]; bool act[2];
#pragma unroll
                for (int c = 0; c < 2; ++c) { bias[c] = ((pick4(mysel[c], jb >> 5) >> (jb & 31)) & 1u) ? 0.f : S_NEG; act[c] = ((pick4(usel[c], jb >> 5) >> (jb & 31)) & 1u) != 0u; }
                wave_block2<0>(gb + i * 16384, gb + i * 16384 + 8192, T, qf, st, bias, act, jb == qb, lo2, hi2, lane, nullptr, 0, 0); }
            P8_BARRIER();
        }
        combine(1);
    }
    {
        att_init(st);
        const int jb0 = qb >= 8 ? qb - 8 : 0, nblk = qb - jb0 + 1, ng = (nblk + 3) >> 2;
        const bf16* k0 = KVB + ((size_t)b * TP + (size_t)jb0 * 64) * NKV + 1024 + g * 64;
        p8_dma_group(k0, k0 + 256, NKV, 0, nblk < 4 ? nblk : 4, L, w, lane);
        for (int gi = 0; gi < ng; ++gi) {
            LAS unsigned char* gb = L + (gi & 1) * P8_GB;
            if (gi + 1 < ng) { const int n2 = nblk - 4 * (gi + 1); p8_dma_group(k0, k0 + 256, NKV, 4 * (gi + 1), n2 < 4 ? n2 : 4, L + ((gi + 1) & 1) * P8_GB, w, lane); P8_WAITV(8); }
            else P8_WAITV(0);
            P8_BARRIER();
            const int nb = nblk - 4 * gi < 4 ? nblk - 4 * gi : 4;
            for (int i = 0; i < nb; ++i) { const int jb = jb0 + 4 * gi + i; int lo2[2], hi2[2]; const bool low = (qb >= 8 && jb == qb - 8), top = (jb == qb);
#pragma unroll
                for (int c = 0; c < 2; ++c) { lo2[c] = low ? tl[c] : 0; hi2[c] = top ? tl[c] : 63; }
                wave_block2<0>(gb + i * 16384, gb + i * 16384 + 8192, T, qf, st, zb, on, low || top, lo2, hi2, lane, nullptr, 0, 0); }
            P8_BARRIER();
        }
        combine(2);
    }
}
constexpr int P8S_WAVE = 11008, P8S_KT = 0, P8S_VT = 32 * KT_STRIDE, P8S_IMP = P8S_VT + 32 * VT_STRIDE, P8S_OL = 8 * P8S_WAVE, P8S_ML = P8S_OL + 8 * 8192, P8S_END = P8S_ML + 8 * 256;
static_assert(P8S_IMP + 8 * 40 * 4 <= P8S_WAVE && P8S_END <= RING_BYTES, "sample attention LDS");
struct P8sRegs { f32x4 k[8], v[8]; };
__device__ __forceinline__ void p8s_load_f32(P8sRegs& R, const float* kp, const float* vp, int lane) {
    asm volatile("" : "+v"(lane)); const int r0 = lane >> 4, ch = lane & 15;
#pragma unroll
    for (int i = 0; i < 8; ++i) { R.k[i] = *(const GAS f32x4*)(kp + (size_t)(4 * i + r0) * 512 + ch * 4); R.v[i] = *(const GAS f32x4*)(vp + (size_t)(4 * i + r0) * 512 + ch * 4); }
}
__device__ __forceinline__ void p8s_store_f32(const P8sRegs& R, LAS unsigned char* kt, LAS unsigned char* vt, int lane) {
    asm volatile("" : "+v"(lane)); const int r0 = lane >> 4, ch = lane & 15;
#pragma unroll
    for (int i = 0; i < 8; ++i) { v2u a, b; a.x = pg8::cvt_pk_bf16(R.k[i][0], R.k[i][1]); a.y = pg8::cvt_pk_bf16(R.k[i][2], R.k[i][3]); b.x = pg8::cvt_pk_bf16(R.v[i][0], R.v[i][1]); b.y = pg8::cvt_pk_bf16(R.v[i][2], R.v[i][3]);
        *(LAS v2u*)(kt + (4 * i + r0) * KT_STRIDE + ch * 8) = a; *(LAS v2u*)(vt + (4 * i + r0) * VT_STRIDE + ch * 8) = b; }
}
__device__ __forceinline__ void p8s_stage_bf16(const bf16* kp, const bf16* vp, size_t stride, int nrows, LAS unsigned char* kt, LAS unsigned char* vt, int lane) {
    asm volatile("" : "+v"(lane));
    v4u rk[4], rv[4]; const int r0 = lane >> 3, ch = lane & 7;
#pragma unroll
    for (int i = 0; i < 4; ++i) { const int row = 8 * i + r0; rk[i] = (v4u){0u, 0u, 0u, 0u}; rv[i] = rk[i];
        if (row < nrows) { rk[i] = *(const GAS v4u*)(kp + (size_t)row * stride + ch * 8); rv[i] = *(const GAS v4u*)(vp + (size_t)row * stride + ch * 8); } }
#pragma unroll
    for (int i = 0; i < 4; ++i) { const int row = 8 * i + r0; *(LAS v4u*)(kt + row * KT_STRIDE + ch * 16) = rk[i]; *(LAS v4u*)(vt + row * VT_STRIDE + ch * 16) = rv[i]; }
}
__device__ __forceinline__ void p8_sample_pair(Frame& F, const Args& A, int u, bool valid) {
    unsigned char* ws = A.ws; const bf16* KVB = (const bf16*)(ws + WS_KVB); const bf16* QB = (const bf16*)(ws + WS_QB); const bf16* KCS = (const bf16*)(ws + WS_KCS);
    const float* GT = (const float*)(ws + WS_GT); bf16* O = (bf16*)(ws + WS_O); const int* ptab = (const int*)A.in[I_PT];
    const int n = u >> 2, g = u & 3, sp = F.wave & 3, q0 = F.wave & 4;
    LAS unsigned char* L = F.lds + RING_OFF + F.wave * P8S_WAVE; LAS unsigned char* kt = L + P8S_KT; LAS unsigned char* vt = L + P8S_VT; LAS float* IMP = (LAS float*)(L + P8S_IMP);
    LAS float* OL = (LAS float*)(F.lds + RING_OFF + P8S_OL); LAS float* ML = (LAS float*)(F.lds + RING_OFF + P8S_ML);
    const int lane = F.lane, l15 = lane & 15, lq = lane >> 4;
    const size_t rowbase = (size_t)MP + (size_t)n * TS;
    bf16x8 qf[2][2];
#pragma unroll
    for (int c = 0; c < 2; ++c)
#pragma unroll
        for (int ks = 0; ks < 2; ++ks) qf[c][ks] = *(const GAS bf16x8*)(QB + (rowbase + 4 * c + (l15 >> 2)) * DM + g * 256 + (l15 & 3) * 64 + ks * 32 + lq * 8);
    int tl[2]; tl[0] = l15 >> 2; tl[1] = tl[0] + 4;
    for (int i = lane; i < 8 * 40; i += 64) IMP[i] = 0.f;
    AttState st; const float zb[2] = {0.f, 0.f}; const bool on[2] = {true, true};
    f32x4 fin[2];
    auto publish = [&]() {
#pragma unroll
        for (int c = 0; c < 2; ++c) { float l = st.l[c]; l += __shfl_xor(l, 16); l += __shfl_xor(l, 32);
            if (lq == 0) { ML[((F.wave * 2 + c) * 16 + l15) * 2] = st.m[c]; ML[((F.wave * 2 + c) * 16 + l15) * 2 + 1] = l; }
#pragma unroll
            for (int d = 0; d < 4; ++d)
#pragma unroll
                for (int r = 0; r < 4; ++r) OL[(F.wave * 32 + (c * 4 + d) * 4 + r) * 64 + lane] = st.o[c][d][r]; }
    };
    auto merge = [&](int br) {
#pragma unroll
        for (int k = 0; k < 2; ++k) { const int p = 2 * sp + k, c = p >> 2, d = p & 3;
#pragma unroll
            for (int r = 0; r < 4; ++r) { const int qrow = 4 * lq + r; float mi[4], li[4], M = -3.0e38f;
#pragma unroll
                for (int i = 0; i < 4; ++i) { mi[i] = ML[(((q0 + i) * 2 + c) * 16 + qrow) * 2]; li[i] = ML[(((q0 + i) * 2 + c) * 16 + qrow) * 2 + 1]; M = fmaxf(M, mi[i]); }
                float Ls = 0.f, Os = 0.f;
#pragma unroll
                for (int i = 0; i < 4; ++i) { const float wgt = __builtin_amdgcn_exp2f(mi[i] - M); Ls += wgt * li[i]; Os += wgt * OL[((q0 + i) * 32 + (c * 4 + d) * 4 + r) * 64 + lane]; }
                const float gt = GT[(rowbase + 4 * c + lq) * 48 + g * 12 + r * 3 + br];
                fin[k][r] += gt * Os / fmaxf(Ls, 1e-30f); } }
    };
#define WSYNC() do { LDS_WAIT(); asm volatile("" ::: "memory"); } while (0)
    if (valid) {
    const bf16* kc0 = KCS + (size_t)n * 128 * 512 + g * 64;
    int clo[2] = {0, 0}, chi[2];
    att_init(st);
    for (int pass = 0; pass < 2; ++pass) {
        if (pass == 1) {
#pragma unroll
            for (int c = 0; c < 2; ++c) { float l = st.l[c]; l += __shfl_xor(l, 16); l += __shfl_xor(l, 32); st.l[c] = 1.0f / fmaxf(l, 1e-30f); } }
        for (int hb = 0; hb < 4; ++hb) {
            WSYNC(); p8s_stage_bf16(kc0 + (size_t)hb * 32 * 512, kc0 + (size_t)hb * 32 * 512 + 256, 512, 32, kt, vt, lane); WSYNC();
            chi[0] = 126 - 32 * hb; chi[1] = chi[0];
            if (pass == 0) wave_block<2, 1>(kt, vt, qf, st, zb, on, hb == 3, clo, chi, lane, nullptr, 0, 0);
            else           wave_block<2, 2>(kt, vt, qf, st, zb, on, hb == 3, clo, chi, lane, IMP, hb * 8, 40);
        }
    }
#pragma unroll
    for (int c = 0; c < 2; ++c)
#pragma unroll
        for (int d = 0; d < 4; ++d)
#pragma unroll
            for (int r = 0; r < 4; ++r) OL[(F.wave * 32 + (c * 4 + d) * 4 + r) * 64 + lane] = st.o[c][d][r];
    WSYNC();
#pragma unroll
    for (int k = 0; k < 2; ++k) { const int p = 2 * sp + k, c = p >> 2, d = p & 3;
#pragma unroll
        for (int r = 0; r < 4; ++r) fin[k][r] = GT[(rowbase + 4 * c + lq) * 48 + g * 12 + r * 3 + 0] * OL[(F.wave * 32 + (c * 4 + d) * 4 + r) * 64 + lane]; }
    }
    unsigned mysel[2][2] = {{0u, 0u}, {0u, 0u}};
    if (valid) {
    WSYNC();
    unsigned selw[8][2];
#pragma unroll
    for (int t8 = 0; t8 < 8; ++t8) { unsigned long long s0, s1; const float v0 = lane < 33 ? IMP[t8 * 40 + lane] : 0.f; select_blocks(v0, 0.f, 32, lane, s0, s1); selw[t8][0] = (unsigned)s0; selw[t8][1] = (unsigned)(s0 >> 32); }
#pragma unroll
    for (int c = 0; c < 2; ++c)
#pragma unroll
        for (int i = 0; i < 2; ++i) { const int tt = l15 >> 2; const unsigned a0 = selw[4 * c + 0][i], a1 = selw[4 * c + 1][i], a2 = selw[4 * c + 2][i], a3 = selw[4 * c + 3][i];
            mysel[c][i] = tt == 0 ? a0 : tt == 1 ? a1 : tt == 2 ? a2 : a3; }
    }
    __syncthreads();
    if (valid) {
        att_init(st);
        const float* cache = A.in[I_CSLC]; int lo2[2] = {0, 0}, hi2[2] = {tl[0], tl[1]};
        P8sRegs R;
        { const int pg = ptab[n * NPAGE + (sp >> 2)]; const float* kp = cache + ((size_t)pg * PAGE + (sp & 3) * 32) * 512 + g * 64; p8s_load_f32(R, kp, kp + 256, lane); }
        for (int hb = sp; hb < 64; hb += 4) {
            WSYNC(); p8s_store_f32(R, kt, vt, lane);
            if (hb + 4 < 64) { const int h2 = hb + 4, pg = ptab[n * NPAGE + (h2 >> 2)]; const float* kp = cache + ((size_t)pg * PAGE + (h2 & 3) * 32) * 512 + g * 64; p8s_load_f32(R, kp, kp + 256, lane); }
            WSYNC();
            const int jb = hb >> 1; float bias[2];
#pragma unroll
            for (int c = 0; c < 2; ++c) bias[c] = (((jb < 32 ? mysel[c][0] : mysel[c][1]) >> (jb & 31)) & 1u) ? 0.f : S_NEG;
            wave_block<2, 0>(kt, vt, qf, st, bias, on, false, lo2, hi2, lane, nullptr, 0, 0);
        }
        if (sp == 0) {
            WSYNC(); { const bf16* kp = KVB + rowbase * NKV + 512 + g * 64; p8s_stage_bf16(kp, kp + 256, NKV, 8, kt, vt, lane); } WSYNC();
            wave_block<2, 0>(kt, vt, qf, st, zb, on, true, lo2, hi2, lane, nullptr, 0, 0);
        }
        publish();
    }
    __syncthreads();
    if (valid) merge(1);
    __syncthreads();
    if (valid) {
        att_init(st);
        const float* sw = A.in[I_SWIN] + (size_t)n * 512 * 512 + g * 64;
        P8sRegs R;
        p8s_load_f32(R, sw + (size_t)sp * 32 * 512, sw + (size_t)sp * 32 * 512 + 256, lane);
        for (int hb = sp; hb < 16; hb += 4) {
            WSYNC(); p8s_store_f32(R, kt, vt, lane);
            if (hb + 4 < 16) p8s_load_f32(R, sw + (size_t)(hb + 4) * 32 * 512, sw + (size_t)(hb + 4) * 32 * 512 + 256, lane);
            WSYNC();
            int lo2[2], hi2[2];
#pragma unroll
            for (int c = 0; c < 2; ++c) { lo2[c] = tl[c] - 32 * hb; hi2[c] = 512 + tl[c] - 32 * hb; }
            wave_block<2, 0>(kt, vt, qf, st, zb, on, hb == 0, lo2, hi2, lane, nullptr, 0, 0);
        }
        if (sp == 0) {
            WSYNC(); { const bf16* kp = KVB + rowbase * NKV + 1024 + g * 64; p8s_stage_bf16(kp, kp + 256, NKV, 8, kt, vt, lane); } WSYNC();
            int lo2[2], hi2[2];
#pragma unroll
            for (int c = 0; c < 2; ++c) { lo2[c] = tl[c] - 512; hi2[c] = tl[c]; }
            wave_block<2, 0>(kt, vt, qf, st, zb, on, true, lo2, hi2, lane, nullptr, 0, 0);
        }
        publish();
    }
    __syncthreads();
    if (valid) { merge(2);
#pragma unroll
        for (int k = 0; k < 2; ++k) { const int p = 2 * sp + k, c = p >> 2, d = p & 3;
#pragma unroll
            for (int r = 0; r < 4; ++r) O[(rowbase + 4 * c + lq) * DM + g * 256 + r * 64 + d * 16 + l15] = (bf16)f2bf(fin[k][r]); } }
    __syncthreads();
#undef WSYNC
}
__device__ __forceinline__ void p8_attention(Frame& F, const Args& A) {
    for (int ub = 2 * F.vcu; ub < NBS * 4; ub += 2 * F.G) { const int u = ub + (F.wave >> 2); p8_sample_pair(F, A, u < NBS * 4 ? u : 0, u < NBS * 4); }
    __syncthreads();
    for (;;) {
        if (F.tid == 0) F.MISC[16] = __hip_atomic_fetch_add((unsigned*)(F.ctl + CW_Q8), 1u, __ATOMIC_RELAXED, __HIP_MEMORY_SCOPE_AGENT);
        __syncthreads();
        const int u = (int)F.MISC[16];
        __syncthreads();
        if (u >= NBP * 128 * 4) break;
        const int qb = 127 - (u >> 3), b = (u >> 2) & 1, g = u & 3; p8_prompt_unit(F, A, b, qb, g);
    }
}
constexpr int N_PHASES = 15;
__global__ void __launch_bounds__(NWAVES * 64, 2) yoco_fwd(Args args) {
    extern __shared__ __attribute__((aligned(16))) unsigned char lds[];
    Frame F;
    F.lds = (LAS unsigned char*)lds; F.MISC = (volatile LAS unsigned*)(F.lds + MISC_OFF);
    F.tid = threadIdx.x; F.lane = F.tid & 63; F.wave = __builtin_amdgcn_readfirstlane(F.tid >> 6);
    F.G = gridDim.x; { const int bx = blockIdx.x; F.vcu = (F.G % 8 == 0) ? (bx % 8) * (F.G / 8) + bx / 8 : bx; }
    unsigned char* ws = args.ws;
    F.ctl = (gu32*)(ws + WS_CTL);
    for (int u = F.tid; u < (LDS_BYTES - LDSCTL_OFF) / 4; u += NWAVES * 64) ((LAS unsigned*)(F.lds + LDSCTL_OFF))[u] = 0u;
    __syncthreads();
    const int lo = args.ph_lo, hi = args.ph_hi;
    const bool multi = (hi - lo) > 1;
    XcdBarrier bar; bar.bar = (unsigned*)(F.ctl + CW_BAR); bar.x = 0; bar.st = nullptr;
    if (multi) bar = xcd_barrier_post((unsigned*)(F.ctl + CW_BAR), F.MISC + 8);
#define IN(k) (lo <= (k) && (k) < hi)
#define SEAM(k) do { if (IN(k) && IN((k) + 1)) xcd_barrier(bar); } while (0)
    bf16* const XB = (bf16*)(ws + WS_XB); bf16* const BBp = (bf16*)(ws + WS_BB); bf16* const VBp = (bf16*)(ws + WS_VB); bf16* const Zp = (bf16*)(ws + WS_Z);
    float* const Hp = (float*)(ws + WS_H); bf16* const HBp = (bf16*)(ws + WS_HB); bf16* const ACTp = (bf16*)(ws + WS_ACT); bf16* const KVBp = (bf16*)(ws + WS_KVB);
    bf16* const QBp = (bf16*)(ws + WS_QB); bf16* const Op = (bf16*)(ws + WS_O); float* const GTp = (float*)(ws + WS_GT);
    float* const SSQ = (float*)(ws + WS_SSQ); constexpr size_t SSQ_STRIDE = (size_t)MT * 16;
    const int c = (int)blockIdx.x;

    const bf16* const WAIN = (const bf16*)(ws + WS_WAIN); const bf16* const WAOUT = (const bf16*)(ws + WS_WAOUT); const bf16* const WKVQ = (const bf16*)(ws + WS_WKVQ); const bf16* const WBOUT = (const bf16*)(ws + WS_WBOUT);
    float* const SSQ0 = SSQ, * const SSQ1 = SSQ + SSQ_STRIDE, * const SSQ2 = SSQ + 2 * SSQ_STRIDE;
#define GEMM(EPI, E, SCH, S, Ap, Wp, N_, K_) pg8::gemm_phase<pg8::EPI, pg8::SCH, PG8_ALIGN, PG8_SP2>(F.lds + RING_OFF, pg8::Gemm{Ap, Wp, MT, N_, K_}, S, E)
    if (IN(0)) { p0_prologue(F, args); }
    SEAM(0);
    if (IN(1)) { pg8::StaticOrder S; S.init(MP, NAIN, F.G, c); pg8::EpiAin E{VBp, BBp, (const float*)(ws + WS_RSTD0)}; GEMM(EpiAin, E, StaticOrder, S, XB, WAIN, NAIN, DM); }
    SEAM(1);
    if (IN(2)) { if (c < 48) { pg8::SubOrder S; S.init(64, 4, 12, 48, c); pg8::EpiAin E{VBp, BBp, (const float*)(ws + WS_RSTD0)}; GEMM(EpiAin, E, SubOrder, S, XB, WAIN, NAIN, DM); }
                 else p2_conv(F, args, 0, MP, 48, F.G - 48); }
    SEAM(2);
    if (IN(3)) { { pg8::StaticOrder S; S.init(MP, DM, F.G, c); pg8::EpiRes E{XB, HBp, SSQ0}; GEMM(EpiRes, E, StaticOrder, S, Zp, WAOUT, DM, DM); }
                 p2_conv(F, args, MP, MT, 0, F.G); }
    SEAM(3);
    if (IN(4)) { if (c >= 240) { pg8::SubOrder S; S.init(64, 4, 4, 16, c - 240); pg8::EpiRes E{XB, HBp, SSQ0}; GEMM(EpiRes, E, SubOrder, S, Zp, WAOUT, DM, DM); }
                 { pg8::StaticOrder S; S.init(MP, NFF, F.G, c); pg8::EpiFfn E{ACTp, SSQ0}; GEMM(EpiFfn, E, StaticOrder, S, HBp, (const bf16*)(ws + WS_WFIN0), NFF, DM); } }
    SEAM(4);
    if (IN(5)) { { pg8::StaticOrder S; S.init(MP, DM, F.G, c); pg8::EpiRes E{HBp, HBp, SSQ1}; GEMM(EpiRes, E, StaticOrder, S, ACTp, (const bf16*)(ws + WS_WFOUT0), DM, DFF); }
                 if (c < 88) { pg8::SubOrder S; S.init(64, 4, 22, 88, c); pg8::EpiFfn E{ACTp, SSQ0}; GEMM(EpiFfn, E, SubOrder, S, HBp, (const bf16*)(ws + WS_WFIN0), NFF, DM); } }
    SEAM(5);
    if (IN(6)) { pg8::EpiKvq EK{KVBp, QBp, GTp, SSQ1, args.out + O_CMPP, args.out + O_CMPS, args.out + O_SLCP, args.out + O_SLCS, args.out + O_WINP, args.out + O_WINS};
                 if (c >= 240) { pg8::SubOrder S; S.init(64, 4, 4, 16, c - 240); pg8::EpiRes E{HBp, HBp, SSQ1}; GEMM(EpiRes, E, SubOrder, S, ACTp, (const bf16*)(ws + WS_WFOUT0), DM, DFF); }
                 else { pg8::StaticOrder S; S.init(MP, NKVQ, 240, c); GEMM(EpiKvq, EK, StaticOrder, S, HBp, WKVQ, NKVQ, DM); } }
    SEAM(6);
    if (IN(7)) { if (c < 44) { pg8::SubOrder S; S.init(64, 4, 11, 44, c); pg8::EpiKvq EK{KVBp, QBp, GTp, SSQ1, args.out + O_CMPP, args.out + O_CMPS, args.out + O_SLCP, args.out + O_SLCS, args.out + O_WINP, args.out + O_WINS};
                     GEMM(EpiKvq, EK, SubOrder, S, HBp, WKVQ, NKVQ, DM); }
                 p7_compress(F, args, 0); }
    SEAM(7);
    if (IN(8)) { p7_compress(F, args, 1); }
    SEAM(8);
    if (IN(9)) { p8_attention(F, args); }
    SEAM(9);
    if (IN(10)) { pg8::StaticOrder S; S.init(MP, DM, F.G, c); pg8::EpiRes E{HBp, HBp, SSQ2}; GEMM(EpiRes, E, StaticOrder, S, Op, WBOUT, DM, DM); }
    SEAM(10);
    if (IN(11)) { if (c >= 240) { pg8::SubOrder S; S.init(64, 4, 4, 16, c - 240); pg8::EpiRes E{HBp, HBp, SSQ2}; GEMM(EpiRes, E, SubOrder, S, Op, WBOUT, DM, DM); }
                  { pg8::StaticOrder S; S.init(MP, NFF, F.G, c); pg8::EpiFfn E{ACTp, SSQ2}; GEMM(EpiFfn, E, StaticOrder, S, HBp, (const bf16*)(ws + WS_WFIN1), NFF, DM); } }
    SEAM(11);
    if (IN(12)) { { pg8::StaticOrder S; S.init(MP, DM, F.G, c); pg8::EpiRes E{HBp, HBp, nullptr}; GEMM(EpiRes, E, StaticOrder, S, ACTp, (const bf16*)(ws + WS_WFOUT1), DM, DFF); }
                  if (c < 88) { pg8::SubOrder S; S.init(64, 4, 22, 88, c); pg8::EpiFfn E{ACTp, SSQ2}; GEMM(EpiFfn, E, SubOrder, S, HBp, (const bf16*)(ws + WS_WFIN1), NFF, DM); } }
    SEAM(12);
    if (IN(13)) { if (c >= 240) { pg8::SubOrder S; S.init(64, 4, 4, 16, c - 240); pg8::EpiRes E{HBp, HBp, nullptr}; GEMM(EpiRes, E, SubOrder, S, ACTp, (const bf16*)(ws + WS_WFOUT1), DM, DFF); }
                  else { p_final(F, args, 0, MP, 0, 240); p_wincopy(F, args, 0, 240); } }
    SEAM(13);
    if (IN(14)) { p_final(F, args, MP, MT, 0, F.G); }
#undef GEMM
#undef IN
#undef SEAM
}

#ifndef MK_PER_PHASE
#define MK_PER_PHASE 0
#endif
extern "C" void kernel_launch(void* const* d_in, const int* in_sizes, int n_in, void* d_out, int out_size, void* d_ws, size_t ws_size, hipStream_t stream) {
    static int grid = 0;
    if (grid == 0) {
        if (n_in != 21 || out_size != (int)O_END || ws_size < WS_END) { fprintf(stderr, "kernel_launch: unexpected shapes (n_in %d out %d ws %zu)\n", n_in, out_size, ws_size); grid = -1; return; }
        int dev = 0, cus = 0, per_cu = 0;
        if (hipGetDevice(&dev) != hipSuccess || hipDeviceGetAttribute(&cus, hipDeviceAttributeMultiprocessorCount, dev) != hipSuccess) { grid = -1; return; }
        if (hipFuncSetAttribute((const void*)yoco_fwd, hipFuncAttributeMaxDynamicSharedMemorySize, LDS_BYTES) != hipSuccess) { fprintf(stderr, "kernel_launch: hipFuncSetAttribute failed\n"); grid = -1; return; }
        if (hipOccupancyMaxActiveBlocksPerMultiprocessor(&per_cu, (const void*)yoco_fwd, NWAVES * 64, LDS_BYTES) != hipSuccess || per_cu < 1) { fprintf(stderr, "kernel_launch: occupancy query says %d\n", per_cu); }
        (void)hipGetLastError();
        grid = cus;
    }
    if (grid < 0) return;
    if (hipMemsetAsync((char*)d_ws + WS_CTL, 0, CTL_ZERO_BYTES, stream) != hipSuccess) return;
    Args a{};
    for (int i = 0; i < 21; ++i) a.in[i] = (const float*)d_in[i];
    a.out = (float*)d_out; a.ws = (unsigned char*)d_ws;
#if MK_PER_PHASE
    for (int p = 0; p < N_PHASES; ++p) { a.ph_lo = p; a.ph_hi = p + 1; hipLaunchKernelGGL(yoco_fwd, dim3(grid), dim3(NWAVES * 64), LDS_BYTES, stream, a); }
#else
    a.ph_lo = 0; a.ph_hi = N_PHASES; hipLaunchKernelGGL(yoco_fwd, dim3(grid), dim3(NWAVES * 64), LDS_BYTES, stream, a);
#endif
}
```

Before: 2.070 ms.

## Merge compress phases with atomic work queue and retune attention inner loops

Several unrelated changes land at once. The compress stage now takes sample-side units from a global atomic counter, so the two compress phases run in one phase and one grid barrier disappears. Attention tracks the softmax row sum with an extra MFMA against a ones vector instead of per-lane adds, uses max3 and DPP reductions, and makes pass 0 load only K for all compressed blocks at once. Also added: a four-way batched top-k selection, register-prefetched loads in the transpose and RMS prologue, and conv weights hoisted out of the row loop. The risks are extra register pressure and the correctness of the dynamic queue counter, which is never visibly reset.

```diff
diff --git a/kernel.hip b/kernel.hip
--- a/kernel.hip
+++ b/kernel.hip
@@ -291,7 +291,7 @@
                  WS_XB = 96 * MiB, WS_BB = 132 * MiB, WS_VB = 168 * MiB, WS_Z = 204 * MiB, WS_H = 240 * MiB, WS_HB = 312 * MiB, WS_ACT = 348 * MiB, WS_KVB = 444 * MiB, WS_QB = 496 * MiB, WS_O = 532 * MiB, WS_OTG = 568 * MiB  , WS_END = 600 * MiB;
 static_assert(WS_XB + (size_t)MT * DM * 2 <= WS_BB && WS_H + (size_t)MT * DM * 4 <= WS_HB && WS_ACT + (size_t)MT * DFF * 2 <= WS_KVB && WS_KVB + (size_t)MT * NKV * 2 <= WS_QB && WS_O + (size_t)MT * DM * 2 <= WS_OTG, "ws map");
 static_assert(WS_SSQ + 4 * (size_t)MT * 16 * 4 <= WS_GT && WS_GT + (size_t)MT * 48 * 4 <= WS_KCP && WS_KCS + (size_t)NBS * 128 * 512 * 2 <= WS_SELS, "ws map 2");
-constexpr int CW_TMO = 0, CW_CODE = 1, CW_Q8 = 64, CW_BAR = 4096;
+constexpr int CW_TMO = 0, CW_CODE = 1, CW_Q8 = 64, CW_Q7 = 256, CW_BAR = 4096;
 constexpr int RING_OFF = 0, RING_BYTES = 155648, LDSCTL_OFF = RING_BYTES, MISC_OFF = LDSCTL_OFF + 320, LDS_BYTES = 159744;
 
 #define GAS __attribute__((address_space(1)))
@@ -387,10 +387,11 @@
     return v;
 }
 __device__ __forceinline__ void tr_item(const float* src, int ldsrc, int scol, int nvalid, const float* kscale, float cscale, bf16* dst, int K, int n0, int k0, LAS float* scr, int lane) {
-#pragma unroll 8
-    for (int i = 0; i < 32; ++i) { const int kk = 2 * i + (lane >> 5), c = lane & 31;
-        float v = 0.f; if (c < nvalid) { v = src[(size_t)(k0 + kk) * ldsrc + scol + c] * cscale; if (kscale) v *= kscale[k0 + kk]; }
-        scr[kk * 33 + c] = v; }
+    { const int c = lane & 31, kh = lane >> 5; float v[32], ks[32];
+#pragma unroll
+    for (int i = 0; i < 32; ++i) { v[i] = 0.f; ks[i] = 1.f; if (c < nvalid) { v[i] = src[(size_t)(k0 + 2 * i + kh) * ldsrc + scol + c]; if (kscale) ks[i] = kscale[k0 + 2 * i + kh]; } }
+#pragma unroll
+    for (int i = 0; i < 32; ++i) scr[(2 * i + kh) * 33 + c] = v[i] * cscale * ks[i]; }
     LDS_WAIT(); asm volatile("" ::: "memory");
     const int c = lane & 7;
 #pragma unroll
@@ -435,16 +436,22 @@
     for (int o = gw; o < 128; o += NGW) { const int k = o >> 6, h = o & 63; const float* pe = A.in[I_PE] + (size_t)k * 2048; const float* w1 = A.in[I_W1] + (size_t)k * 2048 * 64 + h;
         float s = 0.f; for (int i = F.lane; i < 2048; i += 64) s += pe[i] * w1[(size_t)i * 64];
         s = wave_sum(s); if (F.lane == 0) ((float*)(ws + WS_PEB))[o] = s; }
-    for (int m = gw; m < MT; m += NGW) {
-        const float* xrow = m < MP ? A.in[I_XP] + (size_t)m * DM : A.in[I_XS] + (size_t)(m - MP) * DM;
-        const GAS f32x4* xr = (const GAS f32x4*)xrow + F.lane; f32x4 v[4]; float s = 0.f;
-#pragma unroll
-        for (int j = 0; j < 4; ++j) { v[j] = xr[64 * j]; s += (v[j].x * v[j].x + v[j].y * v[j].y) + (v[j].z * v[j].z + v[j].w * v[j].w); }
-        s = wave_sum(s);
-        GAS v2u* o8 = (GAS v2u*)((bf16*)(ws + WS_XB) + (size_t)m * DM) + F.lane;
-#pragma unroll
-        for (int j = 0; j < 4; ++j) { v2u w; w.x = pk2(v[j].x, v[j].y); w.y = pk2(v[j].z, v[j].w); o8[64 * j] = w; }
-        if (F.lane == 0) ((float*)(ws + WS_RSTD0))[m] = __builtin_amdgcn_rsqf(s * (1.0f / DM) + RMS_EPS);
+    for (int m0 = 2 * gw; m0 < MT; m0 += 2 * NGW) {
+        f32x4 v[2][4]; float s[2];
+#pragma unroll
+        for (int r = 0; r < 2; ++r) { const int m = m0 + r; const float* xrow = m < MP ? A.in[I_XP] + (size_t)m * DM : A.in[I_XS] + (size_t)(m - MP) * DM;
+            const GAS f32x4* xr = (const GAS f32x4*)xrow + F.lane;
+#pragma unroll
+            for (int j = 0; j < 4; ++j) v[r][j] = xr[64 * j]; }
+#pragma unroll
+        for (int r = 0; r < 2; ++r) { const int m = m0 + r; s[r] = 0.f;
+#pragma unroll
+            for (int j = 0; j < 4; ++j) s[r] += (v[r][j].x * v[r][j].x + v[r][j].y * v[r][j].y) + (v[r][j].z * v[r][j].z + v[r][j].w * v[r][j].w);
+            s[r] = wave_sum(s[r]);
+            GAS v2u* o8 = (GAS v2u*)((bf16*)(ws + WS_XB) + (size_t)m * DM) + F.lane;
+#pragma unroll
+            for (int j = 0; j < 4; ++j) { v2u wv; wv.x = pk2(v[r][j].x, v[r][j].y); wv.y = pk2(v[r][j].z, v[r][j].w); o8[64 * j] = wv; }
+            if (F.lane == 0) ((float*)(ws + WS_RSTD0))[m] = __builtin_amdgcn_rsqf(s[r] * (1.0f / DM) + RMS_EPS); }
     }
 }
 __device__ __forceinline__ void p_wincopy(Frame& F, const Args& A, int cu_lo, int cu_cnt) {
@@ -462,8 +469,12 @@
     const float* cw = A.in[I_ACONV]; const float* sc = A.in[I_SCONV];
     const int cu = (int)blockIdx.x - cu_lo; if (cu < 0 || cu >= cu_cnt) return;
     const size_t gt = (size_t)cu * 512 + F.tid, GT_ = (size_t)cu_cnt * 512, total = (size_t)(row_hi - row_lo) * 128;
+    const int c8 = (int)(gt & 127) * 8;
+    float cw0[8], cw1[8], cw2[8];
+#pragma unroll
+    for (int e = 0; e < 8; ++e) { cw0[e] = cw[c8 + e]; cw1[e] = cw[DM + c8 + e]; cw2[e] = cw[2 * DM + c8 + e]; }
     for (size_t i = gt; i < total; i += GT_) {
-        const int row = row_lo + (int)(i >> 7), c8 = (int)(i & 127) * 8; int t, tlen; const float* pre = nullptr;
+        const int row = row_lo + (int)(i >> 7); int t, tlen; const float* pre = nullptr;
         if (row < MP) { t = row & (TP - 1); tlen = TP; } else { const int rs = row - MP; t = rs & 7; tlen = TS; pre = sc + (size_t)(rs >> 3) * 2 * DM; }
         const v4u vb = *(const GAS v4u*)(BB + (size_t)row * DM + c8), v2 = *(const GAS v4u*)(VB + (size_t)row * DM + c8);
         float f1[8], f0[8];
@@ -484,7 +495,7 @@
         for (int e = 0; e < 4; ++e) { vv[2 * e] = bf2f(v2[e] & 0xffffu); vv[2 * e + 1] = bf2f(v2[e] >> 16); }
 #pragma unroll
         for (int e = 0; e < 8; ++e) { const float b = bf2f((vb[e >> 1] >> ((e & 1) * 16)) & 0xffffu);
-            z[e] = b * (cw[c8 + e] * f0[e] + cw[DM + c8 + e] * f1[e] + cw[2 * DM + c8 + e] * vv[e]); }
+            z[e] = b * (cw0[e] * f0[e] + cw1[e] * f1[e] + cw2[e] * vv[e]); }
         v4u o; o.x = pk2(z[0], z[1]); o.y = pk2(z[2], z[3]); o.z = pk2(z[4], z[5]); o.w = pk2(z[6], z[7]);
         *(GAS v4u*)(Z + (size_t)row * DM + c8) = o;
         if (t >= tlen - 2) { float* dst = row < MP ? A.out + O_CONVP + ((size_t)(row >> 13) * 2 + (t - (tlen - 2))) * DM + c8
@@ -549,24 +560,40 @@
         else { o.x = pg8::cvt_pk_bf16(R.a[i][0], R.a[i][1]); o.y = pg8::cvt_pk_bf16(R.a[i][2], R.a[i][3]); o.z = pg8::cvt_pk_bf16(R.b[i][0], R.b[i][1]); o.w = pg8::cvt_pk_bf16(R.b[i][2], R.b[i][3]); }
         *(LAS v4u*)(img + p7_swz(pos_l, g, dc)) = o; }
 }
-__device__ __forceinline__ void p7_compress(Frame& F, const Args& A, int mode) {
+__device__ __forceinline__ void p7_compress(Frame& F, const Args& A, int mode, int budget) {
     unsigned char* ws = A.ws; LAS unsigned char* L = F.lds + RING_OFF; LAS unsigned char* hidp = L + P7_HID;
     const bf16* W1T = (const bf16*)(ws + WS_W1T); const bf16* W2T = (const bf16*)(ws + WS_W2T); const float* PEB = (const float*)(ws + WS_PEB);
     const int lane = F.lane, w = F.wave, tid = F.tid, l15 = lane & 15, lq = lane >> 4;
     const int k = F.vcu & 1, cu2 = F.vcu >> 1, ncu2 = (F.G + 1 - k) >> 1;
+    constexpr int NTK = NBS * NPAGE;
+    unsigned* qctr = (unsigned*)(F.ctl + CW_Q7 + 64 * k);
+    P7Unit U, Un; P7Batch R; bool have; int tnext = NTK, tnext2 = NTK;
+    if (mode == 0) { have = p7_unit(0, cu2, ncu2, U); }
+    else {
+        if (budget <= 0) return;
+        const unsigned n0 = budget >= 3 ? 3u : (unsigned)budget;
+        if (tid == 0) F.MISC[17] = __hip_atomic_fetch_add(qctr, n0, __ATOMIC_RELAXED, __HIP_MEMORY_SCOPE_AGENT);
+        __syncthreads();
+        const int t0 = (int)F.MISC[17];
+        __syncthreads();
+        have = t0 < NTK; U.isp = 0; U.seq = t0 >> 4; U.seg = t0 & 15;
+        if (n0 >= 2 && t0 + 1 < NTK) tnext = t0 + 1;
+        if (n0 >= 3 && t0 + 2 < NTK) tnext2 = t0 + 2;
+    }
+    if (!have) return;
     bf16x8 bw[8][4];
 #pragma unroll
     for (int kl = 0; kl < 8; ++kl)
 #pragma unroll
         for (int nt = 0; nt < 4; ++nt) bw[kl][nt] = *(const GAS bf16x8*)(W1T + ((size_t)(k * 64 + nt * 16 + l15)) * 2048 + (8 * w + kl) * 32 + lq * 8);
-    P7Unit U, Un; P7Batch R;
-    int ui = mode; bool have = p7_unit(ui, cu2, ncu2, U);
-    if (have) { p7_load<0, 3>(R, U, k, A, tid); p7_store<0, 3>(R, U, L, tid); p7_load<3, 3>(R, U, k, A, tid); p7_store<3, 3>(R, U, L, tid); p7_load<6, 3>(R, U, k, A, tid); p7_store<6, 3>(R, U, L, tid); }
+    p7_load<0, 3>(R, U, k, A, tid); p7_store<0, 3>(R, U, L, tid); p7_load<3, 3>(R, U, k, A, tid); p7_store<3, 3>(R, U, L, tid); p7_load<6, 3>(R, U, k, A, tid); p7_store<6, 3>(R, U, L, tid);
     __syncthreads();
-    int buf = 0;
+    int buf = 0, nrun = 0;
     while (have) {
         LAS unsigned char* img = L + buf * P7_IMG_BYTES; LAS unsigned char* nimg = L + (buf ^ 1) * P7_IMG_BYTES; LAS float* red = (LAS float*)img;
-        const bool hn = mode == 1 && p7_unit(ui + 1, cu2, ncu2, Un);
+        const bool hn = tnext < NTK; Un.isp = 0; Un.seq = tnext >> 4; Un.seg = tnext & 15;
+        const bool want3 = mode == 1 && tnext2 < NTK && nrun + 3 < budget; unsigned tk = 0u;
+        if (want3 && tid == 0) tk = __hip_atomic_fetch_add(qctr, 1u, __ATOMIC_RELAXED, __HIP_MEMORY_SCOPE_AGENT);
         const int ntok = (U.isp ? U.seg == 63 : U.seg == 15) ? 7 : 8;
         f32x4 acc[2][4];
 #pragma unroll
@@ -593,6 +620,7 @@
             for (int nt = 0; nt < 4; ++nt)
 #pragma unroll
                 for (int rg = 0; rg < 4; ++rg) red[(w * 32 + mt * 16 + 4 * lq + rg) * 64 + nt * 16 + l15] = acc[mt][nt][rg];
+        if (want3 && tid == 0) F.MISC[17] = tk;
         __syncthreads();
         { const int row = tid >> 4, col = (tid & 15) * 4; f32x4 s = *(const LAS f32x4*)(red + row * 64 + col);
 #pragma unroll
@@ -601,6 +629,7 @@
 #pragma unroll
             for (int e = 0; e < 4; ++e) { const float x = s[e] + pb[e]; h[e] = x * __builtin_amdgcn_rcpf(1.0f + __builtin_amdgcn_exp2f(x * -1.4426950408889634f)); }
             v2u o; o.x = pg8::cvt_pk_bf16(h[0], h[1]); o.y = pg8::cvt_pk_bf16(h[2], h[3]); *(LAS v2u*)(hidp + row * P7_HID_STRIDE + col * 2) = o; }
+        const int t3 = want3 ? (int)F.MISC[17] : NTK;
         __syncthreads();
         { const int mt = w >> 2, nt = w & 3; f32x4 a2 = (f32x4){0.f, 0.f, 0.f, 0.f};
 #pragma unroll
@@ -610,18 +639,17 @@
             const int tok = mt * 4 + lq; bf16* kc = U.isp ? (bf16*)(ws + WS_KCP) + (((size_t)U.seq * 512 + U.seg * 8 + tok) * 2 + k) * 256 : (bf16*)(ws + WS_KCS) + (((size_t)U.seq * 128 + U.seg * 8 + tok) * 2 + k) * 256;
 #pragma unroll
             for (int rg = 0; rg < 4; ++rg) kc[rg * 64 + nt * 16 + l15] = (bf16)(tok < ntok ? f2bf(a2[rg]) : 0u); }
-        U = Un; have = hn; ++ui; buf ^= 1;
+        U = Un; have = hn; tnext = tnext2; tnext2 = t3 < NTK ? t3 : NTK; ++nrun; buf ^= 1;
     }
     __syncthreads();
 }
-
 constexpr int KT_STRIDE = 144, VT_STRIDE = 160;
 constexpr float S_NEG = -1.0e30f, M_INIT = -1000.0f, RESC_THR = 8.0f;
 typedef short s16x4 __attribute__((ext_vector_type(4)));
-struct AttState { float m[2], l[2]; f32x4 o[2][4]; };
+struct AttState { float m[2], l[2]; f32x4 o[2][4]; f32x4 lo[2]; };
 __device__ __forceinline__ void att_init(AttState& st) {
 #pragma unroll
-    for (int c = 0; c < 2; ++c) { st.m[c] = M_INIT; st.l[c] = 0.f;
+    for (int c = 0; c < 2; ++c) { st.m[c] = M_INIT; st.l[c] = 0.f; st.lo[c] = (f32x4){0.f, 0.f, 0.f, 0.f};
 #pragma unroll
         for (int d = 0; d < 4; ++d) st.o[c][d] = (f32x4){0.f, 0.f, 0.f, 0.f}; }
 }
@@ -740,16 +768,49 @@
     sel0 = s0; sel1 = s1;
 }
 
+__device__ __forceinline__ void select_blocks4(const float (&v0)[4], const float (&v1)[4], int cur, int lane, unsigned long long (&sel0)[4], unsigned long long (&sel1)[4]) {
+    const bool e0 = lane >= 1 && lane <= cur - 2, e1 = (lane + 64) <= cur - 2;
+    const int nforced = cur >= 2 ? 3 : cur + 1, need = 16 - nforced, nelig = cur - 2 > 0 ? cur - 2 : 0;
+    unsigned long long f0 = 1ull, f1 = 0ull;
+    if (cur < 64) f0 |= 1ull << cur; else f1 |= 1ull << (cur - 64);
+    if (cur >= 1) { if (cur - 1 < 64) f0 |= 1ull << (cur - 1); else f1 |= 1ull << (cur - 65); }
+    if (nelig <= need) { const unsigned long long a = f0 | __ballot(e0), b = f1 | __ballot(e1);
+#pragma unroll
+        for (int t = 0; t < 4; ++t) { sel0[t] = a; sel1[t] = b; }
+        return; }
+    unsigned k0[4], k1[4], T[4];
+#pragma unroll
+    for (int t = 0; t < 4; ++t) { k0[t] = __float_as_uint(v0[t]); k1[t] = __float_as_uint(v1[t]); T[t] = 0u; }
+    for (int bit = 30; bit >= 0; --bit) {
+#pragma unroll
+        for (int t = 0; t < 4; ++t) { const unsigned cand = T[t] | (1u << bit);
+            const int cnt = __popcll(__ballot(e0 && k0[t] >= cand)) + __popcll(__ballot(e1 && k1[t] >= cand));
+            if (cnt >= need) T[t] = cand; } }
+#pragma unroll
+    for (int t = 0; t < 4; ++t) {
+        const unsigned long long g0 = __ballot(e0 && k0[t] > T[t]), g1 = __ballot(e1 && k1[t] > T[t]);
+        unsigned long long q0 = __ballot(e0 && k0[t] == T[t]), q1 = __ballot(e1 && k1[t] == T[t]);
+        int rem = need - (__popcll(g0) + __popcll(g1)); unsigned long long s0 = f0 | g0, s1 = f1 | g1;
+        while (rem > 0 && (q0 | q1)) { if (q0) { const unsigned long long b = q0 & (~q0 + 1ull); s0 |= b; q0 ^= b; } else { const unsigned long long b = q1 & (~q1 + 1ull); s1 |= b; q1 ^= b; } --rem; }
+        sel0[t] = s0; sel1[t] = s1; }
+}
 __device__ __forceinline__ unsigned pick4(const unsigned (&a)[4], int i) { return i == 0 ? a[0] : i == 1 ? a[1] : i == 2 ? a[2] : a[3]; }
 constexpr int P8_GB = 65536, P8_SELB = 2 * P8_GB, P8_IMP = P8_GB  , P8_END = P8_SELB + 64 * 16;
 static_assert(P8_END <= RING_BYTES && 64 * 132 * 4 <= P8_GB, "attention LDS");
+__device__ __forceinline__ float amax3(float a, float b, float c) { float r; asm("v_max3_f32 %0, %1, %2, %3" : "=v"(r) : "v"(a), "v"(b), "v"(c)); return r; }
+__device__ __forceinline__ float amax2(float a, float b) { float r; asm("v_max_f32_e32 %0, %1, %2" : "=v"(r) : "v"(a), "v"(b)); return r; }
 __device__ __forceinline__ float rowmax4(float x) {
-    auto r = __builtin_amdgcn_permlane16_swap(__float_as_uint(x), __float_as_uint(x), false, false); x = fmaxf(__uint_as_float(r[0]), __uint_as_float(r[1]));
-    auto q = __builtin_amdgcn_permlane32_swap(__float_as_uint(x), __float_as_uint(x), false, false); return fmaxf(__uint_as_float(q[0]), __uint_as_float(q[1]));
+    auto r = __builtin_amdgcn_permlane16_swap(__float_as_uint(x), __float_as_uint(x), false, false); x = amax2(__uint_as_float(r[0]), __uint_as_float(r[1]));
+    auto q = __builtin_amdgcn_permlane32_swap(__float_as_uint(x), __float_as_uint(x), false, false); return amax2(__uint_as_float(q[0]), __uint_as_float(q[1]));
 }
 __device__ __forceinline__ float rowsum4(float x) {
     auto r = __builtin_amdgcn_permlane16_swap(__float_as_uint(x), __float_as_uint(x), false, false); x = __uint_as_float(r[0]) + __uint_as_float(r[1]);
     auto q = __builtin_amdgcn_permlane32_swap(__float_as_uint(x), __float_as_uint(x), false, false); return __uint_as_float(q[0]) + __uint_as_float(q[1]);
+}
+__device__ __forceinline__ float quad_sum(float x) {
+    x += __builtin_bit_cast(float, __builtin_amdgcn_mov_dpp(__builtin_bit_cast(int, x), 0xB1, 0xF, 0xF, true));
+    x += __builtin_bit_cast(float, __builtin_amdgcn_mov_dpp(__builtin_bit_cast(int, x), 0x4E, 0xF, 0xF, true));
+    return x;
 }
 struct TileAddr { int kofs[2]; int vofs[4]; };
 __device__ __forceinline__ void tile_addr(TileAddr& T, int lane) {
@@ -794,9 +855,9 @@
             for (int t = 0; t < 4; ++t)
 #pragma unroll
                 for (int r = 0; r < 4; ++r) { const int kk = t * 16 + r; if (kk < l2 || kk > h2) s[c][t][r] = S_NEG; } }
-        float mx = fmaxf(fmaxf(s[c][0][0], s[c][0][1]), fmaxf(s[c][0][2], s[c][0][3]));
-#pragma unroll
-        for (int t = 1; t < 4; ++t) mx = fmaxf(mx, fmaxf(fmaxf(s[c][t][0], s[c][t][1]), fmaxf(s[c][t][2], s[c][t][3])));
+        float mx = amax3(s[c][0][0], s[c][0][1], s[c][0][2]);
+        mx = amax3(mx, s[c][0][3], s[c][1][0]); mx = amax3(mx, s[c][1][1], s[c][1][2]); mx = amax3(mx, s[c][1][3], s[c][2][0]); mx = amax3(mx, s[c][2][1], s[c][2][2]);
+        mx = amax3(mx, s[c][2][3], s[c][3][0]); mx = amax3(mx, s[c][3][1], s[c][3][2]); mx = amax2(mx, s[c][3][3]);
         mx = rowmax4(mx);
         if (MODE == 1) {
             const float dl = fmaxf(mx, 0.f), f = __builtin_amdgcn_exp2f(-dl); st.m[c] += dl; float a = 0.f;
@@ -809,27 +870,25 @@
         }
         if (MODE == 0) {
             if (__any(mx > RESC_THR)) {
-                const float dl = fmaxf(mx, 0.f), f = __builtin_amdgcn_exp2f(-dl); st.m[c] += dl; st.l[c] *= f;
+                const float dl = fmaxf(mx, 0.f), f = __builtin_amdgcn_exp2f(-dl); st.m[c] += dl;
 #pragma unroll
                 for (int t = 0; t < 4; ++t) s[c][t] = s[c][t] - dl;
 #pragma unroll
-                for (int r = 0; r < 4; ++r) { const float fr = __shfl(f, 4 * lq + r);
+                for (int r = 0; r < 4; ++r) { const float fr = __shfl(f, 4 * lq + r); st.lo[c][r] *= fr;
 #pragma unroll
                     for (int dt = 0; dt < 4; ++dt) st.o[c][dt][r] *= fr; }
             }
         }
-        float a = 0.f;
 #pragma unroll
         for (int t = 0; t < 4; ++t)
 #pragma unroll
-            for (int r = 0; r < 4; ++r) { s[c][t][r] = __builtin_amdgcn_exp2f(s[c][t][r]); a += s[c][t][r]; }
-        if (MODE == 0) st.l[c] += a;
+            for (int r = 0; r < 4; ++r) s[c][t][r] = __builtin_amdgcn_exp2f(s[c][t][r]);
         if (MODE == 2) {
             const float li = st.l[c];
 #pragma unroll
             for (int t = 0; t < 4; ++t) { s[c][t] = s[c][t] * li;
                 float ia = 2.f * (s[c][t][0] + s[c][t][1] + s[c][t][2]) + s[c][t][3], ib = s[c][t][3];
-                ia += __shfl_xor(ia, 1); ia += __shfl_xor(ia, 2); ib += __shfl_xor(ib, 1); ib += __shfl_xor(ib, 2);
+                ia = quad_sum(ia); ib = quad_sum(ib);
                 if ((l15 & 3) == 0) { LAS float* ir = imp_row0 + (c * 4 + (l15 >> 2)) * imp_stride + imp_blk0 + 4 * t + lq; atomicAdd((float*)ir, ia); atomicAdd((float*)(ir + 1), ib); } }
         }
 #pragma unroll
@@ -843,15 +902,19 @@
 #pragma unroll
         for (int c = 0; c < 2; ++c) { if (!act[c]) continue;
 #pragma unroll
-            for (int dt = 0; dt < 4; ++dt) st.o[c][dt] = __builtin_amdgcn_mfma_f32_16x16x32_bf16(pfr[c][G], vf[G][dt], st.o[c][dt], 0, 0, 0); }
-}
+            for (int dt = 0; dt < 4; ++dt) st.o[c][dt] = __builtin_amdgcn_mfma_f32_16x16x32_bf16(pfr[c][G], vf[G][dt], st.o[c][dt], 0, 0, 0);
+            if (MODE == 0) { const v4u ow = (v4u){0x3f803f80u, 0x3f803f80u, 0x3f803f80u, 0x3f803f80u};
+                st.lo[c] = __builtin_amdgcn_mfma_f32_16x16x32_bf16(pfr[c][G], __builtin_bit_cast(bf16x8, ow), st.lo[c], 0, 0, 0); } }
+}
+__device__ __forceinline__ void glds16(const void* gsrc, unsigned lds_dst) { unsigned keep;
+    asm volatile("s_mov_b32 %0, m0\n\ts_mov_b32 m0, %2\n\ts_nop 0\n\tglobal_load_lds_dwordx4 %1, off\n\ts_mov_b32 m0, %0" : "=&s"(keep) : "v"(gsrc), "s"(lds_dst) : "memory"); }
 __device__ __forceinline__ void p8_dma_group(const bf16* kbase, const bf16* vbase, size_t row_stride, int blk0, int nblk, LAS unsigned char* gb, int w, int lane) {
     asm volatile("" : "+v"(lane));
     const size_t loff = (size_t)(8 * w + (lane >> 3)) * row_stride + (((lane & 7) ^ (lane >> 3)) << 3);
 #pragma unroll
     for (int i = 0; i < 4; ++i) { const int blk = blk0 + (i < nblk ? i : nblk - 1); const size_t boff = (size_t)blk * 64 * row_stride + loff;
-        __builtin_amdgcn_global_load_lds((const unsigned*)(kbase + boff), (LAS unsigned*)(gb + i * 16384 + w * 1024), 16, 0, 0);
-        __builtin_amdgcn_global_load_lds((const unsigned*)(vbase + boff), (LAS unsigned*)(gb + i * 16384 + 8192 + w * 1024), 16, 0, 0); }
+        glds16(kbase + boff, (unsigned)__builtin_amdgcn_readfirstlane((unsigned)(uintptr_t)(gb + i * 16384 + w * 1024)));
+        glds16(vbase + boff, (unsigned)__builtin_amdgcn_readfirstlane((unsigned)(uintptr_t)(gb + i * 16384 + 8192 + w * 1024))); }
 }
 #define P8_WAITV(n) asm volatile("s_waitcnt vmcnt(" #n ")" ::: "memory")
 #define P8_BARRIER() do { asm volatile("s_waitcnt lgkmcnt(0)" ::: "memory"); __builtin_amdgcn_s_barrier(); asm volatile("" ::: "memory"); } while (0)
@@ -878,9 +941,9 @@
             if (br == 0) {
 #pragma unroll
                 for (int r = 0; r < 4; ++r) linv[r] = 1.f; }
-            else { const float li = 1.0f / fmaxf(rowsum4(st.l[c]), 1e-30f);
-#pragma unroll
-                for (int r = 0; r < 4; ++r) linv[r] = __shfl(li, 4 * lq + r); }
+            else {
+#pragma unroll
+                for (int r = 0; r < 4; ++r) linv[r] = 1.0f / fmaxf(st.lo[c][r], 1e-30f); }
 #pragma unroll
             for (int r = 0; r < 4; ++r) { const float gt = GT[(rowbase + 8 * w + 4 * c + lq) * 48 + g * 12 + r * 3 + br] * linv[r];
 #pragma unroll
@@ -892,27 +955,37 @@
     const bf16* kc0 = KCP + (size_t)b * 512 * 512 + g * 64;
     int clo[2] = {0, 0}, chi[2];
     att_init(st);
-    for (int pass = 0; pass < 2; ++pass) {
-        if (pass == 1) {
-#pragma unroll
-            for (int c = 0; c < 2; ++c) st.l[c] = 1.0f / fmaxf(rowsum4(st.l[c]), 1e-30f); }
-        for (int gi = 0; gi < ncg; ++gi) {
-            const int nb = ncb - 4 * gi < 4 ? ncb - 4 * gi : 4;
-            p8_dma_group(kc0, kc0 + 256, 512, 4 * gi, nb, L, w, lane);
-            P8_WAITV(0); P8_BARRIER();
-            for (int i = 0; i < nb; ++i) { const int blk = 4 * gi + i;
-#pragma unroll
-                for (int c = 0; c < 2; ++c) chi[c] = ((qb * 64 + tl[c] - 31) >> 4) - 64 * blk;
-                if (pass == 0) wave_block2<1>(L + i * 16384, L + i * 16384 + 8192, T, qf, st, zb, on, true, clo, chi, lane, nullptr, 0, 0);
-                else           wave_block2<2>(L + i * 16384, L + i * 16384 + 8192, T, qf, st, zb, on, true, clo, chi, lane, IMP + w * 8 * 132, blk * 16, 132); }
-            P8_BARRIER();
-        }
+    const int imin = (qb * 64 - 31) >> 4;
+    {
+        { int ln = lane; asm volatile("" : "+v"(ln)); const size_t loff = (size_t)(8 * w + (ln >> 3)) * 512 + (((ln & 7) ^ (ln >> 3)) << 3);
+          for (int i = 0; i < ncb; ++i) glds16(kc0 + (size_t)i * 64 * 512 + loff, (unsigned)__builtin_amdgcn_readfirstlane((unsigned)(uintptr_t)(L + i * 8192 + w * 1024))); }
+        P8_WAITV(0); P8_BARRIER();
+        for (int blk = 0; blk < ncb; ++blk) {
+#pragma unroll
+            for (int c = 0; c < 2; ++c) chi[c] = ((qb * 64 + tl[c] - 31) >> 4) - 64 * blk;
+            wave_block2<1>(L + blk * 8192, L, T, qf, st, zb, on, 64 * blk + 63 > imin, clo, chi, lane, nullptr, 0, 0); }
+        P8_BARRIER();
+    }
+#pragma unroll
+    for (int c = 0; c < 2; ++c) st.l[c] = 1.0f / fmaxf(rowsum4(st.l[c]), 1e-30f);
+    for (int gi = 0; gi < ncg; ++gi) {
+        const int nb = ncb - 4 * gi < 4 ? ncb - 4 * gi : 4;
+        p8_dma_group(kc0, kc0 + 256, 512, 4 * gi, nb, L, w, lane);
+        P8_WAITV(0); P8_BARRIER();
+        for (int i = 0; i < nb; ++i) { const int blk = 4 * gi + i;
+#pragma unroll
+            for (int c = 0; c < 2; ++c) chi[c] = ((qb * 64 + tl[c] - 31) >> 4) - 64 * blk;
+            wave_block2<2>(L + i * 16384, L + i * 16384 + 8192, T, qf, st, zb, on, 64 * blk + 63 > imin, clo, chi, lane, IMP + w * 8 * 132, blk * 16, 132); }
+        P8_BARRIER();
     }
     combine(0);
     LDS_WAIT();
-    for (int t8 = 0; t8 < 8; ++t8) { const LAS float* ir = IMP + (w * 8 + t8) * 132; unsigned long long s0, s1;
-        select_blocks(ir[lane], ir[lane + 64], qb, lane, s0, s1);
-        if (lane == 0) { LAS unsigned* sb = SELB + (w * 8 + t8) * 4; sb[0] = (unsigned)s0; sb[1] = (unsigned)(s0 >> 32); sb[2] = (unsigned)s1; sb[3] = (unsigned)(s1 >> 32); } }
+    for (int h4 = 0; h4 < 2; ++h4) { float v0[4], v1[4]; unsigned long long s0[4], s1[4];
+#pragma unroll
+        for (int t = 0; t < 4; ++t) { const LAS float* ir = IMP + (w * 8 + h4 * 4 + t) * 132; v0[t] = ir[lane]; v1[t] = ir[lane + 64]; }
+        select_blocks4(v0, v1, qb, lane, s0, s1);
+#pragma unroll
+        for (int t = 0; t < 4; ++t) if (lane == 0) { LAS unsigned* sb = SELB + (w * 8 + h4 * 4 + t) * 4; sb[0] = (unsigned)s0[t]; sb[1] = (unsigned)(s0[t] >> 32); sb[2] = (unsigned)s1[t]; sb[3] = (unsigned)(s1[t] >> 32); } }
     LDS_WAIT();
     unsigned mysel[2][4], usel[2][4];
 #pragma unroll
@@ -1178,10 +1251,8 @@
     SEAM(6);
     if (IN(7)) { if (c < 44) { pg8::SubOrder S; S.init(64, 4, 11, 44, c); pg8::EpiKvq EK{KVBp, QBp, GTp, SSQ1, args.out + O_CMPP, args.out + O_CMPS, args.out + O_SLCP, args.out + O_SLCS, args.out + O_WINP, args.out + O_WINS};
                      GEMM(EpiKvq, EK, SubOrder, S, HBp, WKVQ, NKVQ, DM); }
-                 p7_compress(F, args, 0); }
+                 p7_compress(F, args, 0, 1); p7_compress(F, args, 1, 4096); }
     SEAM(7);
-    if (IN(8)) { p7_compress(F, args, 1); }
-    SEAM(8);
     if (IN(9)) { p8_attention(F, args); }
     SEAM(9);
     if (IN(10)) { pg8::StaticOrder S; S.init(MP, DM, F.G, c); pg8::EpiRes E{HBp, HBp, SSQ2}; GEMM(EpiRes, E, StaticOrder, S, Op, WBOUT, DM, DM); }
```

After: 2.003 ms. 1.03x faster.
